# Kernel tuning notes

Hardware: AMD Instinct MI355X
Metric: run time of the kernel (lower is better)

The kernel has to match this reference:

```python
"""Hybrid chunk-causal streaming encoder trunk: DEPTH interleaved residual layers.

Layer i uses token mixer (i mod 2): 0 = Mamba-2 SSD mixer, 1 = differential attention.
Every layer is followed by a gated ConvFFN channel mixer. All sub-layers are pre-RMSNorm residual.

Inputs:
  x         (BATCH, SEQ, D_MODEL) float32  residual stream
  positions (BATCH, SEQ) int32             absolute frame positions (stream offset + index)
  plus per-layer parameters (see setup_inputs)
Output:
  (BATCH, SEQ, D_MODEL) float32
"""
import math
import jax, jax.numpy as jnp
from jax import lax

D_MODEL = 1024
BATCH = 8
SEQ = 2048
DEPTH = 4

CHUNK = 64
N_MIXERS = 2
N_SSD_LAYERS = (DEPTH + 1) // 2
N_ATTN_LAYERS = DEPTH // 2
EPS = 1e-6

SSD_EXPAND = 2
SSD_D_INNER = SSD_EXPAND * D_MODEL
SSD_HEAD_DIM = 64
SSD_HEADS = SSD_D_INNER // SSD_HEAD_DIM
SSD_GROUPS = 4
SSD_HEADS_PER_GROUP = SSD_HEADS // SSD_GROUPS
SSD_STATE = 128
SSD_CONV = 4
SSD_CONV_CH = SSD_D_INNER + 2 * SSD_GROUPS * SSD_STATE
SSD_IN = SSD_D_INNER + SSD_CONV_CH + SSD_HEADS

ATTN_HEADS = 8
ATTN_HEAD_DIM = D_MODEL // ATTN_HEADS // 2
ATTN_V_DIM = 2 * ATTN_HEAD_DIM
ATTN_IN = 3 * D_MODEL
ROPE_THETA = 500000.0
ROPE_DIM = ATTN_HEAD_DIM // 4
Q_BLOCK = 128

D_FF = 2816
FFN_CONV = 3


def rmsnorm(x, g):
    xf = x.astype(jnp.float32)
    y = xf * lax.rsqrt(jnp.mean(xf * xf, axis=-1, keepdims=True) + EPS)
    return (y * g).astype(x.dtype)


def causal_dwconv(x, w, b):
    k_width = w.shape[0]
    s = x.shape[1]
    xp = jnp.pad(x, ((0, 0), (k_width - 1, 0), (0, 0)))
    y = b
    for k in range(k_width):
        y = y + w[k] * xp[:, k:k + s]
    return y


def rope_tables(positions):
    inv_freq = ROPE_THETA ** (-jnp.arange(0, ROPE_DIM, 2, dtype=jnp.float32) / ROPE_DIM)
    ang = positions.astype(jnp.float32)[..., None] * inv_freq
    return jnp.cos(ang), jnp.sin(ang)


def apply_partial_rope(t, cos, sin):
    half = ROPE_DIM // 2
    c = cos[:, :, None, None, :]
    s = sin[:, :, None, None, :]
    tf = t.astype(jnp.float32)
    x1, x2, rest = tf[..., :half], tf[..., half:ROPE_DIM], tf[..., ROPE_DIM:]
    out = jnp.concatenate([x1 * c - x2 * s, x2 * c + x1 * s, rest], axis=-1)
    return out.astype(t.dtype)


def ssd_mixer(xn, in_w, conv_w, conv_b, dt_bias, a_log, d_skip, norm_g, out_w):
    b, s, _ = xn.shape
    nc = s // CHUNK
    G, R, P, N = SSD_GROUPS, SSD_HEADS_PER_GROUP, SSD_HEAD_DIM, SSD_STATE
    proj = xn @ in_w
    z = proj[..., :SSD_D_INNER]
    xbc = proj[..., SSD_D_INNER:SSD_D_INNER + SSD_CONV_CH]
    dt = proj[..., SSD_D_INNER + SSD_CONV_CH:]
    xbc = jax.nn.silu(causal_dwconv(xbc, conv_w, conv_b))
    xs = xbc[..., :SSD_D_INNER].reshape(b, nc, CHUNK, G, R, P)
    Bm = xbc[..., SSD_D_INNER:SSD_D_INNER + G * N].reshape(b, nc, CHUNK, G, N)
    Cm = xbc[..., SSD_D_INNER + G * N:].reshape(b, nc, CHUNK, G, N)
    dt = jax.nn.softplus(dt + dt_bias).reshape(b, nc, CHUNK, G, R)
    a = -jnp.exp(a_log).reshape(G, R)
    dA = (dt * a).transpose(0, 3, 4, 1, 2)
    x_dt = xs * dt[..., None]
    a_cs = jnp.cumsum(dA, axis=-1)
    seg = a_cs[..., :, None] - a_cs[..., None, :]
    tril = jnp.tril(jnp.ones((CHUNK, CHUNK), dtype=bool))
    lmat = jnp.where(tril, jnp.exp(jnp.where(tril, seg, -jnp.inf)), 0.0)
    cb = jnp.einsum("bclgn,bcsgn->bgcls", Cm, Bm)
    y_diag = jnp.einsum("bgrcls,bcsgrp->bclgrp", cb[:, :, None] * lmat, x_dt)
    decay = jnp.exp(a_cs[..., -1:] - a_cs)
    states = jnp.einsum("bclgn,bgrcl,bclgrp->cbgrpn", Bm, decay, x_dt)
    chunk_decay = jnp.exp(a_cs[..., -1]).transpose(3, 0, 1, 2)

    def step(h, inp):
        st, dec = inp
        return dec[..., None, None] * h + st, h

    _, h_in = lax.scan(step, jnp.zeros_like(states[0]), (states, chunk_decay))
    y_off = jnp.einsum("bclgn,cbgrpn,bgrcl->bclgrp", Cm, h_in, jnp.exp(a_cs))
    y = y_diag + y_off + xs * d_skip.reshape(G, R)[:, :, None]
    y = y.reshape(b, s, SSD_D_INNER)
    yg = (y * jax.nn.silu(z)).reshape(b, s, G, SSD_D_INNER // G)
    yg = rmsnorm(yg, 1.0).reshape(b, s, SSD_D_INNER) * norm_g
    return yg.astype(xn.dtype) @ out_w


def diff_attention(xn, cos, sin, in_w, q_norm_g, k_norm_g, lq1, lk1, lq2, lk2,
                   subln_g, out_w, lambda_init):
    b, s, _ = xn.shape
    H, HD = ATTN_HEADS, ATTN_HEAD_DIM
    proj = xn @ in_w
    q = proj[..., :D_MODEL].reshape(b, s, H, 2, HD)
    k = proj[..., D_MODEL:2 * D_MODEL].reshape(b, s, H, 2, HD)
    v = proj[..., 2 * D_MODEL:].reshape(b, s, H, ATTN_V_DIM)
    q = apply_partial_rope(rmsnorm(q, q_norm_g), cos, sin)
    k = apply_partial_rope(rmsnorm(k, k_norm_g), cos, sin)
    lam = (jnp.exp(jnp.sum(lq1.astype(jnp.float32) * lk1.astype(jnp.float32)))
           - jnp.exp(jnp.sum(lq2.astype(jnp.float32) * lk2.astype(jnp.float32)))
           + lambda_init)
    scale = 1.0 / math.sqrt(HD)
    outs = []
    for blk in range(s // Q_BLOCK):
        q0, q1 = blk * Q_BLOCK, (blk + 1) * Q_BLOCK
        qb = q[:, q0:q1]
        kc = k[:, :q1]
        vc = v[:, :q1]
        sc = jnp.einsum("bqhcd,bkhcd->bhcqk", qb, kc).astype(jnp.float32) * scale
        q_chunk = (q0 + jnp.arange(Q_BLOCK)) // CHUNK
        k_chunk = jnp.arange(q1) // CHUNK
        allowed = k_chunk[None, :] <= q_chunk[:, None]
        sc = jnp.where(allowed, sc, -jnp.inf)
        p = jax.nn.softmax(sc, axis=-1)
        attn = p[:, :, 0] - lam * p[:, :, 1]
        outs.append(jnp.einsum("bhqk,bkhe->bqhe", attn.astype(v.dtype), vc))
    o = jnp.concatenate(outs, axis=1)
    o = rmsnorm(o, subln_g) * (1.0 - lambda_init)
    return o.reshape(b, s, H * ATTN_V_DIM).astype(xn.dtype) @ out_w


def conv_ffn(xn, up_w, conv_w, conv_b, down_w):
    h = causal_dwconv(xn @ up_w, conv_w, conv_b)
    g, u = h[..., :D_FF], h[..., D_FF:]
    return (jax.nn.silu(g) * u) @ down_w


def setup_inputs(seed: int = 0) -> dict:
    key = jax.random.key(seed)
    ks = jax.random.split(key, 32)
    f32 = jnp.float32

    def nrm(k, shape, std):
        return jax.random.normal(k, shape, f32) * std

    def gain(k, shape):
        return 1.0 + 0.05 * jax.random.normal(k, shape, f32)

    out_scale = 1.0 / math.sqrt(2 * DEPTH)
    x = jax.random.normal(ks[0], (BATCH, SEQ, D_MODEL), f32)
    start = jax.random.randint(ks[1], (BATCH,), 0, 64) * CHUNK
    positions = (start[:, None] + jnp.arange(SEQ)[None, :]).astype(jnp.int32)
    dt0 = jnp.exp(jax.random.uniform(ks[6], (N_SSD_LAYERS, SSD_HEADS), f32,
                                     math.log(0.001), math.log(0.1)))
    return {
        "x": x,
        "positions": positions,
        "norm_mix_g": gain(ks[2], (DEPTH, D_MODEL)),
        "norm_ffn_g": gain(ks[3], (DEPTH, D_MODEL)),
        "ssd_in_w": nrm(ks[4], (N_SSD_LAYERS, D_MODEL, SSD_IN), D_MODEL ** -0.5),
        "ssd_conv_w": nrm(ks[5], (N_SSD_LAYERS, SSD_CONV, SSD_CONV_CH), SSD_CONV ** -0.5),
        "ssd_conv_b": nrm(ks[7], (N_SSD_LAYERS, SSD_CONV_CH), 0.02),
        "ssd_dt_bias": dt0 + jnp.log(-jnp.expm1(-dt0)),
        "ssd_a_log": jnp.log(jax.random.uniform(ks[8], (N_SSD_LAYERS, SSD_HEADS), f32, 1.0, 16.0)),
        "ssd_d": gain(ks[9], (N_SSD_LAYERS, SSD_HEADS)),
        "ssd_norm_g": gain(ks[10], (N_SSD_LAYERS, SSD_D_INNER)),
        "ssd_out_w": nrm(ks[11], (N_SSD_LAYERS, SSD_D_INNER, D_MODEL), SSD_D_INNER ** -0.5 * out_scale),
        "attn_in_w": nrm(ks[12], (N_ATTN_LAYERS, D_MODEL, ATTN_IN), D_MODEL ** -0.5),
        "attn_q_norm_g": gain(ks[13], (N_ATTN_LAYERS, ATTN_HEAD_DIM)),
        "attn_k_norm_g": gain(ks[14], (N_ATTN_LAYERS, ATTN_HEAD_DIM)),
        "attn_lq1": nrm(ks[15], (N_ATTN_LAYERS, ATTN_HEAD_DIM), 0.1),
        "attn_lk1": nrm(ks[16], (N_ATTN_LAYERS, ATTN_HEAD_DIM), 0.1),
        "attn_lq2": nrm(ks[17], (N_ATTN_LAYERS, ATTN_HEAD_DIM), 0.1),
        "attn_lk2": nrm(ks[18], (N_ATTN_LAYERS, ATTN_HEAD_DIM), 0.1),
        "attn_subln_g": gain(ks[19], (N_ATTN_LAYERS, ATTN_V_DIM)),
        "attn_out_w": nrm(ks[20], (N_ATTN_LAYERS, D_MODEL, D_MODEL), D_MODEL ** -0.5 * out_scale),
        "ffn_up_w": nrm(ks[21], (DEPTH, D_MODEL, 2 * D_FF), D_MODEL ** -0.5),
        "ffn_conv_w": nrm(ks[22], (DEPTH, FFN_CONV, 2 * D_FF), FFN_CONV ** -0.5),
        "ffn_conv_b": nrm(ks[23], (DEPTH, 2 * D_FF), 0.02),
        "ffn_down_w": nrm(ks[24], (DEPTH, D_FF, D_MODEL), D_FF ** -0.5 * out_scale),
    }


def reference(x, positions, norm_mix_g, norm_ffn_g,
              ssd_in_w, ssd_conv_w, ssd_conv_b, ssd_dt_bias, ssd_a_log, ssd_d,
              ssd_norm_g, ssd_out_w,
              attn_in_w, attn_q_norm_g, attn_k_norm_g, attn_lq1, attn_lk1,
              attn_lq2, attn_lk2, attn_subln_g, attn_out_w,
              ffn_up_w, ffn_conv_w, ffn_conv_b, ffn_down_w):
    cos, sin = rope_tables(positions)
    for i in range(DEPTH):
        j = i // N_MIXERS
        h = rmsnorm(x, norm_mix_g[i])
        if i % N_MIXERS == 0:
            x = x + ssd_mixer(h, ssd_in_w[j], ssd_conv_w[j], ssd_conv_b[j],
                              ssd_dt_bias[j], ssd_a_log[j], ssd_d[j],
                              ssd_norm_g[j], ssd_out_w[j])
        else:
            lambda_init = 0.8 - 0.6 * math.exp(-0.3 * i)
            x = x + diff_attention(h, cos, sin, attn_in_w[j], attn_q_norm_g[j],
                                   attn_k_norm_g[j], attn_lq1[j], attn_lk1[j],
                                   attn_lq2[j], attn_lk2[j], attn_subln_g[j],
                                   attn_out_w[j], lambda_init)
        h = rmsnorm(x, norm_ffn_g[i])
        x = x + conv_ffn(h, ffn_up_w[i], ffn_conv_w[i], ffn_conv_b[i], ffn_down_w[i])
    return x
```

## Files before the change

kernel.hip:

```cpp
#include <hip/hip_runtime.h>
#include <stdint.h>
#include <math.h>
#include <cstdio>
namespace pg8 {
#define PG8_LAS __attribute__((address_space(3)))
typedef unsigned short bf16_t;
typedef short bf16x8 __attribute__((ext_vector_type(8)));
typedef float f32x4 __attribute__((ext_vector_type(4)));
typedef unsigned u32x4 __attribute__((ext_vector_type(4)));
typedef unsigned u32x2 __attribute__((ext_vector_type(2)));
constexpr int BM = 256, BK = 64, HALF = 128, HTB = HALF * BK * 2  , STAGE_BYTES = 8 * HTB, NXCD = 8, WGM = 8;

__host__ __device__ __forceinline__ int lds_byte(int r, int c) { const int st = (r >> 4) * 2 + (c >> 5), rr = r & 15, cc = c & 31, ob = rr * 64 + cc * 2; return st * 1024 + (ob ^ (((ob >> 9) & 1) << 5)); }
__host__ __device__ __forceinline__ void stage_rc(int b, int& R, int& C) { const int st = b / 1024, sb = b % 1024, swz = sb ^ (((sb >> 9) & 1) << 5); R = (st >> 1) * 16 + swz / 64; C = (st & 1) * 32 + (swz % 64) / 2; }
__host__ __device__ __forceinline__ int perm32(int rho) { const int n = rho >> 4, i = rho & 15; return 8 * (i >> 2) + 4 * n + (i & 3); }

struct Unit { int pm, pn; };
struct Gemm { const bf16_t* A; const bf16_t* Bt; int lda, K, a_stride, a_off; };

struct StaticOrder {
    int nM, nN, nwg, G, c;
    __host__ __device__ void init(int nM_, int nN_, int G_, int c_) { nM = nM_; nN = nN_; nwg = nM * nN; G = G_; c = c_; }
    __host__ __device__ bool next(int i, Unit& u) const {
        const long L = (long)i * G + c; if (L >= nwg) return false;
        int wgid = (int)L; { const int q = nwg / NXCD, r = nwg % NXCD, xcd = wgid % NXCD, off = wgid / NXCD; wgid = (xcd < r ? xcd * (q + 1) : r * (q + 1) + (xcd - r) * q) + off; }
        const int nig = WGM * nN, gid = wgid / nig, fm = gid * WGM, gsz = (nM - fm) < WGM ? (nM - fm) : WGM;
        u.pm = fm + ((wgid % nig) % gsz); u.pn = (wgid % nig) / gsz; return true;
    }
};

__device__ __forceinline__ unsigned cvt_pk_bf16(float lo, float hi) { unsigned r; asm volatile("v_cvt_pk_bf16_f32 %0, %1, %2" : "=v"(r) : "v"(lo), "v"(hi)); return r; }

template <class Epi, class Sched>
__device__ __forceinline__ void gemm_phase(PG8_LAS unsigned char* lds, PG8_LAS unsigned char* elds, const Gemm g, const Sched& S, const Epi& E) {
    int tid = threadIdx.x; asm volatile("" : "+v"(tid));
    const int wid = __builtin_amdgcn_readfirstlane(tid >> 6), lane = tid & 63, wr = wid >> 2, wc = wid & 3, fr = lane & 15, fq = lane >> 4;
    const int K = g.K, nt = K / BK, lda = g.lda;
    unsigned voffA[2], voffB[2]; int aoff, boff;
#define PG8_LANECONST() do { int t_ = threadIdx.x; asm volatile("" : "+v"(t_)); const int fr_ = t_ & 15, fq_ = (t_ >> 4) & 3; \
        _Pragma("unroll") for (int i = 0; i < 2; ++i) { int R, C; stage_rc(t_ * 16 + i * 8192, R, C); const int Rb = Epi::PERM ? ((R & ~31) + perm32(R & 31)) : R; \
            const int Ra = Epi::ROWIL ? ((R & ~63) | ((R & 15) << 2) | ((R >> 4) & 3)) : R;     \
            voffA[i] = (unsigned)(Ra * lda + C) * 2u; voffB[i] = (unsigned)(Rb * K + C) * 2u; } \
        aoff = lds_byte(wr * 64 + fr_, fq_ * 8); boff = lds_byte(wc * 32 + fr_, fq_ * 8); } while (0)
    PG8_LANECONST();
    const size_t kstep = (size_t)(BK * 2);
    const size_t hstepA = (size_t)HALF * lda * 2, hstepB = (size_t)HALF * K * 2;
    const size_t tstepB = 2 * hstepB;
    const unsigned ldsw = (unsigned)wid * 1024u;
#define PG8_SA(b, h) (((b) * 2 + (h)) * HTB)
#define PG8_SB(b, h) ((4 + (b) * 2 + (h)) * HTB)
#define PG8_STAGE(bufoff, gbase, voff) do { _Pragma("unroll") for (int _i = 0; _i < 2; ++_i) \
        __builtin_amdgcn_global_load_lds((const unsigned*)((const char*)(gbase) + (voff)[_i]), (PG8_LAS unsigned*)(lds + (bufoff) + ldsw + _i * 8192), 16, 0, 0); } while (0)
#define PG8_LDA(dst, b, h) do { _Pragma("unroll") for (int m = 0; m < 4; ++m) _Pragma("unroll") for (int k = 0; k < 2; ++k) dst[m][k] = *(const PG8_LAS bf16x8*)(lds + PG8_SA(b, h) + aoff + m * 2048 + k * 1024); } while (0)
#define PG8_LDB(dst, b, h) do { _Pragma("unroll") for (int n = 0; n < 2; ++n) _Pragma("unroll") for (int k = 0; k < 2; ++k) dst[n][k] = *(const PG8_LAS bf16x8*)(lds + PG8_SB(b, h) + boff + n * 2048 + k * 1024); } while (0)
#define PG8_MMA(ai, bj, At, Bt) do { __builtin_amdgcn_s_setprio(1); _Pragma("unroll") for (int m = 0; m < 4; ++m) _Pragma("unroll") for (int n = 0; n < 2; ++n) _Pragma("unroll") for (int k = 0; k < 2; ++k) \
        acc[ai][bj][m][n] = __builtin_amdgcn_mfma_f32_16x16x32_bf16(Bt[n][k], At[m][k], acc[ai][bj][m][n], 0, 0, 0); __builtin_amdgcn_s_setprio(0); } while (0)
#define PG8_WAIT_V(n) asm volatile("s_waitcnt vmcnt(" #n ")" ::: "memory")
#define PG8_WAIT_L(n) asm volatile("s_waitcnt lgkmcnt(" #n ")" ::: "memory")
#define PG8_BAR __builtin_amdgcn_s_barrier()
#define PG8_SCHED __builtin_amdgcn_sched_barrier(0)
    Unit cur, nxt; int ui = 0;
    if (!S.next(0, cur)) return;
    if constexpr (Epi::KGROUP) E.unit_begin(cur, elds);
    float zf = 0.f; asm volatile("" : "+v"(zf));
    f32x4 acc[2][2][4][2];
#pragma unroll
    for (int a = 0; a < 2; ++a)
#pragma unroll
        for (int b = 0; b < 2; ++b)
#pragma unroll
            for (int m = 0; m < 4; ++m)
#pragma unroll
                for (int n = 0; n < 2; ++n) acc[a][b][m][n] = (f32x4){zf, zf, zf, zf};
    bf16x8 At[4][2], B0[2][2], B1[2][2];
    const char* cA = (const char*)g.A + ((long)cur.pm * g.a_stride + g.a_off) * (long)lda * 2; const char* cB = (const char*)g.Bt + (size_t)cur.pn * tstepB;
    PG8_STAGE(PG8_SB(0, 0), cB, voffB); PG8_STAGE(PG8_SB(0, 1), cB + hstepB, voffB); PG8_STAGE(PG8_SA(0, 0), cA, voffA); PG8_STAGE(PG8_SA(0, 1), cA + hstepA, voffA);
    if (wr == 1) PG8_BAR;
    PG8_WAIT_V(2); PG8_BAR;
    PG8_STAGE(PG8_SB(1, 0), cB + kstep, voffB); PG8_STAGE(PG8_SA(1, 0), cA + kstep, voffA); PG8_STAGE(PG8_SB(1, 1), cB + hstepB + kstep, voffB);
    PG8_WAIT_V(6); PG8_BAR;
    for (;;) {
        const bool has_next = S.next(ui + 1, nxt);
        const char* nA = has_next ? (const char*)g.A + ((long)nxt.pm * g.a_stride + g.a_off) * (long)lda * 2 : cA; const char* nB = has_next ? (const char*)g.Bt + (size_t)nxt.pn * tstepB : cB;
        for (int t = 0; t < nt; t += 2) {
            const bool last = (t == nt - 2);
            const char* a1 = cA + (size_t)(t + 1) * kstep;
            const char* a2 = last ? nA : cA + (size_t)(t + 2) * kstep; const char* b2 = last ? nB : cB + (size_t)(t + 2) * kstep;
            const char* a3 = a2 + kstep; const char* b3 = b2 + kstep;
            if constexpr (Epi::KGROUP) { if (t > 0 && (t & 7) == 0) E.kgroup(acc, t >> 3, wr, elds); }
            PG8_LDB(B0, 0, 0); PG8_LDB(B1, 0, 1); PG8_SCHED; PG8_LDA(At, 0, 0); PG8_STAGE(PG8_SA(1, 1), a1 + hstepA, voffA);
            PG8_WAIT_V(8); PG8_WAIT_L(0); PG8_BAR; PG8_MMA(0, 0, At, B0); PG8_MMA(0, 1, At, B1); PG8_BAR; PG8_SCHED;
            PG8_LDA(At, 0, 1); PG8_STAGE(PG8_SB(0, 0), b2, voffB); PG8_STAGE(PG8_SB(0, 1), b2 + hstepB, voffB); PG8_STAGE(PG8_SA(0, 0), a2, voffA);
            PG8_WAIT_V(8); PG8_WAIT_L(0); PG8_BAR; PG8_MMA(1, 0, At, B0); PG8_MMA(1, 1, At, B1); PG8_BAR; PG8_SCHED;
            PG8_LDB(B0, 1, 0); PG8_LDB(B1, 1, 1); PG8_SCHED; PG8_LDA(At, 1, 0); PG8_STAGE(PG8_SA(0, 1), a2 + hstepA, voffA);
            PG8_WAIT_V(8); PG8_WAIT_L(0); PG8_BAR; PG8_MMA(0, 0, At, B0); PG8_MMA(0, 1, At, B1); PG8_BAR; PG8_SCHED;
            PG8_LDA(At, 1, 1); PG8_STAGE(PG8_SB(1, 0), b3, voffB); PG8_STAGE(PG8_SB(1, 1), b3 + hstepB, voffB); PG8_STAGE(PG8_SA(1, 0), a3, voffA);
            PG8_WAIT_V(8); PG8_WAIT_L(0); PG8_BAR; PG8_MMA(1, 0, At, B0); PG8_MMA(1, 1, At, B1); PG8_BAR; PG8_SCHED;
        }
        if (wr == 0) PG8_BAR;
        E(acc, cur, wr, wc, elds);
        if (!has_next) break;
#pragma unroll
        for (int a = 0; a < 2; ++a)
#pragma unroll
            for (int b = 0; b < 2; ++b)
#pragma unroll
                for (int m = 0; m < 4; ++m)
#pragma unroll
                    for (int n = 0; n < 2; ++n) acc[a][b][m][n] = (f32x4){zf, zf, zf, zf};
        cur = nxt; cA = nA; cB = nB; ++ui;
        if constexpr (Epi::KGROUP) E.unit_begin(cur, elds);
        PG8_LANECONST();
        if (wr == 1) PG8_BAR;
    }
    PG8_WAIT_V(0);
    PG8_BAR;
#undef PG8_LANECONST
#undef PG8_SA
#undef PG8_SB
#undef PG8_STAGE
#undef PG8_LDA
#undef PG8_LDB
#undef PG8_MMA
}
}
namespace epi {
using pg8::f32x4; using pg8::u32x4; using pg8::u32x2; using pg8::bf16_t; using pg8::Unit; using pg8::cvt_pk_bf16;
constexpr int MROWS = 16384, DMODEL = 1024;
constexpr float EPS = 1e-6f;
#define EPI_LAS __attribute__((address_space(3)))

__device__ __forceinline__ float row_rstd(const float* ssq, int row) {
    const f32x4 a = *(const f32x4*)(ssq + (size_t)row * 4);
    const float s = (a[0] + a[1]) + (a[2] + a[3]);
    return 1.0f / sqrtf(s * (1.0f / DMODEL) + EPS);
}
template <int MSTEP> __device__ __forceinline__ void rstd8(const float* ssq, int row0, bool clamp, float (&rs)[2][4]) {
    f32x4 p[2][4];
#pragma unroll
    for (int ai = 0; ai < 2; ++ai)
#pragma unroll
        for (int m = 0; m < 4; ++m) { int row = row0 + ai * 128 + m * MSTEP; if (clamp) row = row < 0 ? 0 : (row >= MROWS ? MROWS - 1 : row); p[ai][m] = *(const f32x4*)(ssq + (size_t)row * 4); }
#pragma unroll
    for (int ai = 0; ai < 2; ++ai)
#pragma unroll
        for (int m = 0; m < 4; ++m) { const f32x4 a = p[ai][m]; rs[ai][m] = 1.0f / sqrtf(((a[0] + a[1]) + (a[2] + a[3])) * (1.0f / DMODEL) + EPS); }
}
template <int CTRL> __device__ __forceinline__ float dppf(float old, float src) {
    return __builtin_bit_cast(float, __builtin_amdgcn_update_dpp(__builtin_bit_cast(int, old), __builtin_bit_cast(int, src), CTRL, 0xF, 0xF, false));
}
template <int CTRL> __device__ __forceinline__ float dppa(float src) {
    return __builtin_bit_cast(float, __builtin_amdgcn_mov_dpp(__builtin_bit_cast(int, src), CTRL, 0xF, 0xF, true));
}
__device__ __forceinline__ f32x4 silu4(f32x4 v) {
    const f32x4 t = v * (-1.4426950408889634f); f32x4 e;
#pragma unroll
    for (int i = 0; i < 4; ++i) e[i] = __builtin_amdgcn_exp2f(t[i]);
    e = e + 1.0f;
#pragma unroll
    for (int i = 0; i < 4; ++i) e[i] = __builtin_amdgcn_rcpf(e[i]);
    return v * e;
}
template <int CTRL> __device__ __forceinline__ float dppz(float src) {
    return __builtin_bit_cast(float, __builtin_amdgcn_update_dpp(0, __builtin_bit_cast(int, src), CTRL, 0xF, 0xF, true));
}
__device__ __forceinline__ float silu_fast(float v) { return v * __builtin_amdgcn_rcpf(1.0f + __builtin_amdgcn_exp2f(-1.4426950408889634f * v)); }

struct EpiResidual {
    static constexpr bool PERM = false, ROWIL = false, KGROUP = false;
    const float* xin; float* xout; bf16_t* xb; float* ssq; int dry;
    __device__ __forceinline__ void operator()(f32x4 (&acc)[2][2][4][2], const Unit& u, int wr, int wc, EPI_LAS unsigned char* elds) const {
        int fr, fq; { int t_ = threadIdx.x; asm volatile("" : "+v"(t_)); fr = t_ & 15; fq = (t_ >> 4) & 3; }
        EPI_LAS float* P = (EPI_LAS float*)elds;
        const int col0 = u.pn * 256 + wc * 32 + 4 * fq;
#pragma unroll
        for (int ai = 0; ai < 2; ++ai) {
            f32x4 xv[4][2][2];
#pragma unroll
            for (int m = 0; m < 4; ++m)
#pragma unroll
                for (int bj = 0; bj < 2; ++bj)
#pragma unroll
                    for (int n = 0; n < 2; ++n) xv[m][bj][n] = *(const f32x4*)(xin + (size_t)(u.pm * 256 + ai * 128 + wr * 64 + m * 16 + fr) * DMODEL + col0 + bj * 128 + n * 16);
#pragma unroll
            for (int m = 0; m < 4; ++m) {
                const int row = u.pm * 256 + ai * 128 + wr * 64 + m * 16 + fr;
                const size_t off = (size_t)row * DMODEL + col0;
                float s = 0.f;
#pragma unroll
                for (int bj = 0; bj < 2; ++bj)
#pragma unroll
                    for (int n = 0; n < 2; ++n) {
                        const size_t o = off + bj * 128 + n * 16;
                        const f32x4 v = xv[m][bj][n] + acc[ai][bj][m][n];
                        if (!dry) *(f32x4*)(xout + o) = v;
                        u32x2 w; w.x = cvt_pk_bf16(v[0], v[1]); w.y = cvt_pk_bf16(v[2], v[3]);
                        *(u32x2*)(xb + o) = w;
                        s += (v[0] * v[0] + v[1] * v[1]) + (v[2] * v[2] + v[3] * v[3]);
                    }
                s += __shfl_xor(s, 16); s += __shfl_xor(s, 32);
                if (fq == 0) P[(ai * 128 + wr * 64 + m * 16 + fr) * 4 + wc] = s;
            }
            asm volatile("" ::: "memory");
        }
        asm volatile("s_waitcnt lgkmcnt(0)" ::: "memory"); __builtin_amdgcn_s_barrier(); asm volatile("" ::: "memory");
        { const int t = (wr * 4 + wc) * 64 + fq * 16 + fr; if (t < 256) { const f32x4 p = *(const EPI_LAS f32x4*)(P + t * 4); ssq[(size_t)(u.pm * 256 + t) * 4 + u.pn] = (p[0] + p[1]) + (p[2] + p[3]); } }
        asm volatile("s_waitcnt lgkmcnt(0)" ::: "memory"); __builtin_amdgcn_s_barrier(); asm volatile("" ::: "memory");
    }
};

struct EpiResidualG {
    static constexpr bool PERM = false, ROWIL = false, KGROUP = true;
    const float* xin; float* xout; bf16_t* xb; float* ssq; const float* ssqp; int dry;
    __device__ __forceinline__ void unit_begin(const Unit& u, EPI_LAS unsigned char* elds) const {
        int t = threadIdx.x; asm volatile("" : "+v"(t));
        if (t < 256) {
            const f32x4* p = (const f32x4*)(ssqp + (size_t)(u.pm * 256 + t) * 32);
            float r[4];
#pragma unroll
            for (int g = 0; g < 4; ++g) { const f32x4 a = p[2 * g], b = p[2 * g + 1]; r[g] = 1.0f / sqrtf((((a[0] + a[1]) + (a[2] + a[3])) + ((b[0] + b[1]) + (b[2] + b[3]))) * (1.0f / 512.0f) + EPS); }
            *(EPI_LAS f32x4*)(elds + 4096 + t * 16) = (f32x4){r[0] / r[1], r[1] / r[2], r[2] / r[3], r[3]};
        }
    }
    __device__ __forceinline__ void kgroup(f32x4 (&acc)[2][2][4][2], int g, int wr, EPI_LAS unsigned char* elds) const {
        int fr; { int t_ = threadIdx.x; asm volatile("" : "+v"(t_)); fr = t_ & 15; }
        const EPI_LAS float* RG = (const EPI_LAS float*)(elds + 4096) + (g - 1);
#pragma unroll
        for (int ai = 0; ai < 2; ++ai)
#pragma unroll
            for (int m = 0; m < 4; ++m) {
                const float f = RG[(ai * 128 + wr * 64 + m * 16 + fr) * 4];
#pragma unroll
                for (int bj = 0; bj < 2; ++bj) { acc[ai][bj][m][0] *= f; acc[ai][bj][m][1] *= f; }
            }
    }
    __device__ __forceinline__ void operator()(f32x4 (&acc)[2][2][4][2], const Unit& u, int wr, int wc, EPI_LAS unsigned char* elds) const {
        kgroup(acc, 4, wr, elds);
        const EpiResidual R{xin, xout, xb, ssq, dry};
        R(acc, u, wr, wc, elds);
    }
};

struct EpiSsdIn {
    static constexpr bool PERM = true, ROWIL = false, KGROUP = false;
    bf16_t* proj; float* dt; const float* dtbias; const float* ssq;
    __device__ __forceinline__ void operator()(f32x4 (&acc)[2][2][4][2], const Unit& u, int wr, int wc, EPI_LAS unsigned char*) const {
        int fr, fq; { int t_ = threadIdx.x; asm volatile("" : "+v"(t_)); fr = t_ & 15; fq = (t_ >> 4) & 3; }
        float rsv[2][4]; rstd8<16>(ssq, u.pm * 256 + wr * 64 + fr, false, rsv);
#pragma unroll
        for (int ai = 0; ai < 2; ++ai)
#pragma unroll
            for (int m = 0; m < 4; ++m) {
                const int row = u.pm * 256 + ai * 128 + wr * 64 + m * 16 + fr;
                const float rs = rsv[ai][m];
                if (u.pn < 20) {
#pragma unroll
                    for (int bj = 0; bj < 2; ++bj) {
                        const f32x4 v0 = acc[ai][bj][m][0] * rs, v1 = acc[ai][bj][m][1] * rs;
                        u32x4 w; w.x = cvt_pk_bf16(v0[0], v0[1]); w.y = cvt_pk_bf16(v0[2], v0[3]); w.z = cvt_pk_bf16(v1[0], v1[1]); w.w = cvt_pk_bf16(v1[2], v1[3]);
                        *(u32x4*)(proj + (size_t)row * 5120 + u.pn * 256 + bj * 128 + wc * 32 + 8 * fq) = w;
                    }
                } else if (wc == 0) {
#pragma unroll
                    for (int n = 0; n < 2; ++n) {
                        const int c = 8 * fq + 4 * n;
                        const f32x4 b = *(const f32x4*)(dtbias + c);
                        f32x4 v = acc[ai][0][m][n] * rs + b, o;
#pragma unroll
                        for (int e = 0; e < 4; ++e) o[e] = fmaxf(v[e], 0.f) + log1pf(expf(-fabsf(v[e])));
                        *(f32x4*)(dt + (size_t)row * 32 + c) = o;
                    }
                }
            }
    }
};

struct EpiQKV {
    static constexpr bool PERM = true, ROWIL = false, KGROUP = false;
    bf16_t* proj; const float* ssq; const float* qg; const float* kg; const float* rope;
    __device__ __forceinline__ void operator()(f32x4 (&acc)[2][2][4][2], const Unit& u, int wr, int wc, EPI_LAS unsigned char* elds) const {
        int fr, fq; { int t_ = threadIdx.x; asm volatile("" : "+v"(t_)); fr = t_ & 15; fq = (t_ >> 4) & 3; }
        EPI_LAS float* P = (EPI_LAS float*)elds;
        EPI_LAS f32x4* RT = (EPI_LAS f32x4*)(elds + 8192);
        const bool isqk = u.pn < 8;
        f32x4 rp_[2];
        const int t_id = (wr * 4 + wc) * 64 + fq * 16 + fr;
        if (isqk) {
#pragma unroll
            for (int i = 0; i < 2; ++i) rp_[i] = *(const f32x4*)(rope + (size_t)u.pm * 256 * 16 + (size_t)(t_id * 2 + i) * 4);
        }
        float rsv[2][4]; rstd8<16>(ssq, u.pm * 256 + wr * 64 + fr, false, rsv);
#pragma unroll
        for (int ai = 0; ai < 2; ++ai)
#pragma unroll
            for (int m = 0; m < 4; ++m) {
                const int trow = ai * 128 + wr * 64 + m * 16 + fr;
                const float rs = rsv[ai][m];
#pragma unroll
                for (int bj = 0; bj < 2; ++bj) {
                    acc[ai][bj][m][0] *= rs; acc[ai][bj][m][1] *= rs;
                    if (isqk) {
                        const f32x4 a = acc[ai][bj][m][0], b = acc[ai][bj][m][1];
                        float s = ((a[0] * a[0] + a[1] * a[1]) + (a[2] * a[2] + a[3] * a[3])) + ((b[0] * b[0] + b[1] * b[1]) + (b[2] * b[2] + b[3] * b[3]));
                        s += __shfl_xor(s, 16); s += __shfl_xor(s, 32);
                        if (fq == 0) P[trow * 8 + bj * 4 + wc] = s;
                    }
                }
            }
        if (isqk) { RT[t_id * 2] = rp_[0]; RT[t_id * 2 + 1] = rp_[1]; }
        if (isqk) {
            asm volatile("s_waitcnt lgkmcnt(0)" ::: "memory"); __builtin_amdgcn_s_barrier(); asm volatile("" ::: "memory");
            const float* g = (u.pn < 4) ? qg : kg;
            const int d0 = 32 * (wc & 1) + 8 * fq;
            const f32x4 g0 = *(const f32x4*)(g + d0), g1 = *(const f32x4*)(g + d0 + 4);
            const float qs = (u.pn < 4) ? (1.4426950408889634f * 0.125f) : 1.0f;
            const bool dorope = (wc & 1) == 0;
#pragma unroll
            for (int ai = 0; ai < 2; ++ai)
#pragma unroll
                for (int m = 0; m < 4; ++m) {
                    const int trow = ai * 128 + wr * 64 + m * 16 + fr;
                    const int row = u.pm * 256 + trow;
                    f32x4 c0 = {1.f, 1.f, 1.f, 1.f}, c1 = c0, s0 = {0.f, 0.f, 0.f, 0.f}, s1 = s0;
                    if (dorope && fq < 2) {
                        c0 = RT[trow * 4 + 0]; c1 = RT[trow * 4 + 1]; s0 = RT[trow * 4 + 2]; s1 = RT[trow * 4 + 3];
                        if (fq == 0) { s0 = -s0; s1 = -s1; }
                    }
#pragma unroll
                    for (int bj = 0; bj < 2; ++bj) {
                        const float tot = P[trow * 8 + bj * 4 + wc] + P[trow * 8 + bj * 4 + (wc ^ 1)];
                        const float nr = qs / sqrtf(tot * (1.0f / 64.0f) + EPS);
                        f32x4 v0 = acc[ai][bj][m][0] * g0 * nr, v1 = acc[ai][bj][m][1] * g1 * nr;
                        if (dorope) {
                            f32x4 o0, o1;
#pragma unroll
                            for (int e = 0; e < 4; ++e) { o0[e] = __shfl_xor(v0[e], 16); o1[e] = __shfl_xor(v1[e], 16); }
                            v0 = v0 * c0 + o0 * s0; v1 = v1 * c1 + o1 * s1;
                        }
                        u32x4 w; w.x = cvt_pk_bf16(v0[0], v0[1]); w.y = cvt_pk_bf16(v0[2], v0[3]); w.z = cvt_pk_bf16(v1[0], v1[1]); w.w = cvt_pk_bf16(v1[2], v1[3]);
                        *(u32x4*)(proj + (size_t)row * 3072 + u.pn * 256 + bj * 128 + wc * 32 + 8 * fq) = w;
                    }
                    asm volatile("" ::: "memory");
                }
            asm volatile("s_waitcnt lgkmcnt(0)" ::: "memory"); __builtin_amdgcn_s_barrier(); asm volatile("" ::: "memory");
        } else {
#pragma unroll
            for (int ai = 0; ai < 2; ++ai)
#pragma unroll
                for (int m = 0; m < 4; ++m) {
                    const int row = u.pm * 256 + ai * 128 + wr * 64 + m * 16 + fr;
#pragma unroll
                    for (int bj = 0; bj < 2; ++bj) {
                        const f32x4 v0 = acc[ai][bj][m][0], v1 = acc[ai][bj][m][1];
                        u32x4 w; w.x = cvt_pk_bf16(v0[0], v0[1]); w.y = cvt_pk_bf16(v0[2], v0[3]); w.z = cvt_pk_bf16(v1[0], v1[1]); w.w = cvt_pk_bf16(v1[2], v1[3]);
                        *(u32x4*)(proj + (size_t)row * 3072 + u.pn * 256 + bj * 128 + wc * 32 + 8 * fq) = w;
                    }
                }
        }
    }
};

struct EpiSsdConv {
    static constexpr bool PERM = true, ROWIL = true, KGROUP = false;
    bf16_t* zp; bf16_t* xbc; float* dt; const float* ssq; const float* cp;
    template <bool MASK>
    __device__ __forceinline__ void conv_body(f32x4 (&acc)[2][2][4][2], const Unit& u, int wr, int wc, int fr, int fq, const EPI_LAS f32x4* hb, int R0) const {
        bf16_t* const obase = (u.pn < 8) ? zp + u.pn * 256 : xbc + (u.pn - 8) * 256;
        const int old_ = (u.pn < 8) ? 2048 : 3072;
#pragma unroll
        for (int bj = 0; bj < 2; ++bj) {
            u32x2 keep[2][4];
#pragma unroll
            for (int n = 0; n < 2; ++n) {
                const int tc = bj * 128 + wc * 32 + 8 * fq + 4 * n;
                const EPI_LAS float* pt = (const EPI_LAS float*)((const EPI_LAS unsigned char*)hb + 12288) + tc;
                const f32x4 bb = *(const EPI_LAS f32x4*)pt, w0 = *(const EPI_LAS f32x4*)(pt + 256), w1 = *(const EPI_LAS f32x4*)(pt + 512), w2 = *(const EPI_LAS f32x4*)(pt + 768), w3 = *(const EPI_LAS f32x4*)(pt + 1024);
#pragma unroll
                for (int ai = 0; ai < 2; ++ai) {
                    f32x4 h1 = {0.f, 0.f, 0.f, 0.f}, h2 = h1, h3 = h1;
                    const int pwr = wr ^ 1, pai = (wr == 1) ? ai : ai - 1;
                    if (pai >= 0 && fr == 0) { const int idx = (((pwr * 2 + pai) * 4 + wc) * 3 * 4 + fq) * 4 + bj * 2 + n;
                        h1 = hb[idx]; h2 = hb[idx + 16]; h3 = hb[idx + 32]; }
                    const f32x4 v0 = acc[ai][bj][0][n], v1 = acc[ai][bj][1][n], v2 = acc[ai][bj][2][n], v3 = acc[ai][bj][3][n];
                    f32x4 p1, p2, p3;
#pragma unroll
                    for (int e = 0; e < 4; ++e) { p1[e] = dppf<0x111>(h1[e], v1[e]); p2[e] = dppf<0x111>(h2[e], v2[e]); p3[e] = dppf<0x111>(h3[e], v3[e]); }
#pragma unroll
                    for (int m = 0; m < 4; ++m) {
                        const int trow = ai * 128 + wr * 64 + 4 * fr + m, row = R0 + trow;
                        const f32x4 cv = (m == 0) ? v0 : (m == 1) ? v1 : (m == 2) ? v2 : v3;
                        f32x4 x1 = (m == 0) ? p3 : (m == 1) ? v0 : (m == 2) ? v1 : v2;
                        f32x4 x2 = (m == 0) ? p2 : (m == 1) ? p3 : (m == 2) ? v0 : v1;
                        f32x4 x3 = (m == 0) ? p1 : (m == 1) ? p2 : (m == 2) ? p3 : v0;
                        if (MASK) { const int ts = row & 2047; const f32x4 z4 = {0.f, 0.f, 0.f, 0.f}; if (ts < 1) x1 = z4; if (ts < 2) x2 = z4; if (ts < 3) x3 = z4; }
                        const bool valid = trow >= 3 && row < MROWS;
                        const f32x4 o = silu4(bb + w0 * x3 + w1 * x2 + w2 * x1 + w3 * cv);
                        if (n == 0) { keep[ai][m].x = cvt_pk_bf16(o[0], o[1]); keep[ai][m].y = cvt_pk_bf16(o[2], o[3]); }
                        else if (valid) {
                            u32x4 w; w.x = keep[ai][m].x; w.y = keep[ai][m].y; w.z = cvt_pk_bf16(o[0], o[1]); w.w = cvt_pk_bf16(o[2], o[3]);
                            *(u32x4*)(obase + (size_t)row * old_ + tc - 4) = w;
                        }
                    }
                    asm volatile("" ::: "memory");
                }
            }
        }
    }
    __device__ __forceinline__ void operator()(f32x4 (&acc)[2][2][4][2], const Unit& u, int wr, int wc, EPI_LAS unsigned char* elds) const {
        int fr, fq; { int t_ = threadIdx.x; asm volatile("" : "+v"(t_)); fr = t_ & 15; fq = (t_ >> 4) & 3; }
        const int R0 = u.pm * 253 - 3;
        EPI_LAS f32x4* hb = (EPI_LAS f32x4*)elds;
        const int t_id = (wr * 4 + wc) * 64 + fq * 16 + fr;
        f32x4 pld = {0.f, 0.f, 0.f, 0.f};
        if (t_id < 320) pld = *(const f32x4*)(cp + (size_t)(t_id >> 6) * 5376 + u.pn * 256 + (t_id & 63) * 4);
        { float rsv[2][4]; rstd8<1>(ssq, R0 + wr * 64 + 4 * fr, true, rsv);
#pragma unroll
          for (int ai = 0; ai < 2; ++ai)
#pragma unroll
            for (int m = 0; m < 4; ++m)
#pragma unroll
                for (int bj = 0; bj < 2; ++bj) { acc[ai][bj][m][0] *= rsv[ai][m]; acc[ai][bj][m][1] *= rsv[ai][m]; } }
        if (t_id < 320) *(EPI_LAS f32x4*)((EPI_LAS unsigned char*)hb + 12288 + t_id * 16) = pld;
        if (u.pn == 20) {
            if (wc == 0) {
#pragma unroll
                for (int ai = 0; ai < 2; ++ai)
#pragma unroll
                    for (int m = 0; m < 4; ++m) {
                        const int trow = ai * 128 + wr * 64 + 4 * fr + m, row = R0 + trow;
                        if (trow >= 3 && row < MROWS) {
#pragma unroll
                            for (int n = 0; n < 2; ++n) {
                                const int c = 8 * fq + 4 * n;
                                const f32x4 b = *(const f32x4*)(cp + 20 * 256 + c);
                                f32x4 v = acc[ai][0][m][n] + b, o;
#pragma unroll
                                for (int e = 0; e < 4; ++e) o[e] = fmaxf(v[e], 0.f) + log1pf(expf(-fabsf(v[e])));
                                *(f32x4*)(dt + (size_t)row * 32 + c) = o;
                            }
                        }
                    }
            }
            return;
        }
        if (fr == 15) {
#pragma unroll
            for (int ai = 0; ai < 2; ++ai)
#pragma unroll
                for (int m = 1; m < 4; ++m) {
                    const int idx = ((((wr * 2 + ai) * 4 + wc) * 3 + (m - 1)) * 4 + fq) * 4;
                    hb[idx + 0] = acc[ai][0][m][0]; hb[idx + 1] = acc[ai][0][m][1]; hb[idx + 2] = acc[ai][1][m][0]; hb[idx + 3] = acc[ai][1][m][1];
                }
        }
        asm volatile("s_waitcnt lgkmcnt(0)" ::: "memory"); __builtin_amdgcn_s_barrier(); asm volatile("" ::: "memory");
        const int tf = (u.pm * 253) & 2047;
        if (tf <= 2 || tf + 252 >= 2048) conv_body<true>(acc, u, wr, wc, fr, fq, hb, R0); else conv_body<false>(acc, u, wr, wc, fr, fq, hb, R0);
        asm volatile("s_waitcnt lgkmcnt(0)" ::: "memory"); __builtin_amdgcn_s_barrier(); asm volatile("" ::: "memory");
    }
};

struct EpiConvGate {
    static constexpr bool PERM = true, ROWIL = true, KGROUP = false;
    bf16_t* H; const float* ssq; const float* cw; const float* cb; int dry;
    template <bool MASK>
    __device__ __forceinline__ void body(f32x4 (&acc)[2][2][4][2], const Unit& u, int wr, int wc, int fr, int fq, const EPI_LAS f32x4* hb, int R0) const {
        constexpr int DFF = 2816;
        u32x2 keep[2][4];
#pragma unroll
        for (int n = 0; n < 2; ++n) {
            const int ch = u.pn * 128 + wc * 32 + 8 * fq + 4 * n;
            const EPI_LAS float* pt = (const EPI_LAS float*)((const EPI_LAS unsigned char*)hb + 8192) + wc * 32 + 8 * fq + 4 * n;
            const f32x4 bg = *(const EPI_LAS f32x4*)pt, bu = *(const EPI_LAS f32x4*)(pt + 128);
            const f32x4 w0g = *(const EPI_LAS f32x4*)(pt + 256), w0u = *(const EPI_LAS f32x4*)(pt + 384), w1g = *(const EPI_LAS f32x4*)(pt + 512), w1u = *(const EPI_LAS f32x4*)(pt + 640), w2g = *(const EPI_LAS f32x4*)(pt + 768), w2u = *(const EPI_LAS f32x4*)(pt + 896);
#pragma unroll
            for (int ai = 0; ai < 2; ++ai) {
                f32x4 hg2 = {0.f, 0.f, 0.f, 0.f}, hg3 = hg2, hu2 = hg2, hu3 = hg2;
                const int pwr = wr ^ 1, pai = (wr == 1) ? ai : ai - 1;
                if (pai >= 0 && fr == 0) { const int idx = (((pwr * 2 + pai) * 4 + wc) * 2 * 4 + fq) * 4;
                    hg2 = hb[idx + n]; hu2 = hb[idx + 2 + n]; hg3 = hb[idx + 16 + n]; hu3 = hb[idx + 16 + 2 + n]; }
                const f32x4 g0 = acc[ai][0][0][n], g1_ = acc[ai][0][1][n], g2_ = acc[ai][0][2][n], g3_ = acc[ai][0][3][n];
                const f32x4 u0 = acc[ai][1][0][n], u1_ = acc[ai][1][1][n], u2_ = acc[ai][1][2][n], u3_ = acc[ai][1][3][n];
                f32x4 pg2, pg3, pu2, pu3;
#pragma unroll
                for (int e = 0; e < 4; ++e) { pg2[e] = dppf<0x111>(hg2[e], g2_[e]); pg3[e] = dppf<0x111>(hg3[e], g3_[e]); pu2[e] = dppf<0x111>(hu2[e], u2_[e]); pu3[e] = dppf<0x111>(hu3[e], u3_[e]); }
#pragma unroll
                for (int m = 0; m < 4; ++m) {
                    const int trow = ai * 128 + wr * 64 + 4 * fr + m, row = R0 + trow;
                    const f32x4 cg = (m == 0) ? g0 : (m == 1) ? g1_ : (m == 2) ? g2_ : g3_, cu = (m == 0) ? u0 : (m == 1) ? u1_ : (m == 2) ? u2_ : u3_;
                    f32x4 xg1 = (m == 0) ? pg3 : (m == 1) ? g0 : (m == 2) ? g1_ : g2_, xg2 = (m == 0) ? pg2 : (m == 1) ? pg3 : (m == 2) ? g0 : g1_;
                    f32x4 xu1 = (m == 0) ? pu3 : (m == 1) ? u0 : (m == 2) ? u1_ : u2_, xu2 = (m == 0) ? pu2 : (m == 1) ? pu3 : (m == 2) ? u0 : u1_;
                    if (MASK) { const int ts = row & 2047; const f32x4 z4 = {0.f, 0.f, 0.f, 0.f}; if (ts < 1) { xg1 = z4; xu1 = z4; } if (ts < 2) { xg2 = z4; xu2 = z4; } }
                    const f32x4 gv = bg + w0g * xg2 + w1g * xg1 + w2g * cg;
                    const f32x4 uv = bu + w0u * xu2 + w1u * xu1 + w2u * cu;
                    const f32x4 o = silu4(gv) * uv;
                    if (n == 0) { keep[ai][m].x = cvt_pk_bf16(o[0], o[1]); keep[ai][m].y = cvt_pk_bf16(o[2], o[3]); }
                    else if (trow >= 2 && row < MROWS && !dry) {
                        u32x4 w; w.x = keep[ai][m].x; w.y = keep[ai][m].y; w.z = cvt_pk_bf16(o[0], o[1]); w.w = cvt_pk_bf16(o[2], o[3]);
                        *(u32x4*)(H + (size_t)row * DFF + ch - 4) = w;
                    }
                }
                asm volatile("" ::: "memory");
            }
        }
    }
    __device__ __forceinline__ void operator()(f32x4 (&acc)[2][2][4][2], const Unit& u, int wr, int wc, EPI_LAS unsigned char* elds) const {
        int fr, fq; { int t_ = threadIdx.x; asm volatile("" : "+v"(t_)); fr = t_ & 15; fq = (t_ >> 4) & 3; }
        const int R0 = u.pm * 254 - 2;
        EPI_LAS f32x4* hb = (EPI_LAS f32x4*)elds;
        const int t_id = (wr * 4 + wc) * 64 + fq * 16 + fr;
        f32x4 pld = {0.f, 0.f, 0.f, 0.f};
        if (t_id < 256) { const int k = t_id >> 5, c = u.pn * 128 + (t_id & 31) * 4; pld = *(const f32x4*)((k < 2 ? cb + k * 2816 : cw + (size_t)(k - 2) * 2816) + c); }
        { float rsv[2][4]; rstd8<1>(ssq, R0 + wr * 64 + 4 * fr, true, rsv);
#pragma unroll
          for (int ai = 0; ai < 2; ++ai)
#pragma unroll
            for (int m = 0; m < 4; ++m)
#pragma unroll
                for (int bj = 0; bj < 2; ++bj) { acc[ai][bj][m][0] *= rsv[ai][m]; acc[ai][bj][m][1] *= rsv[ai][m]; } }
        if (t_id < 256) *(EPI_LAS f32x4*)((EPI_LAS unsigned char*)hb + 8192 + t_id * 16) = pld;
        if (fr == 15) {
#pragma unroll
            for (int ai = 0; ai < 2; ++ai)
#pragma unroll
                for (int m = 2; m < 4; ++m) {
                    const int idx = ((((wr * 2 + ai) * 4 + wc) * 2 + (m - 2)) * 4 + fq) * 4;
                    hb[idx + 0] = acc[ai][0][m][0]; hb[idx + 1] = acc[ai][0][m][1]; hb[idx + 2] = acc[ai][1][m][0]; hb[idx + 3] = acc[ai][1][m][1];
                }
        }
        asm volatile("s_waitcnt lgkmcnt(0)" ::: "memory"); __builtin_amdgcn_s_barrier(); asm volatile("" ::: "memory");
        const int tf = (u.pm * 254) & 2047;
        if (dry < 2) { if (tf <= 1 || tf + 253 >= 2048) body<true>(acc, u, wr, wc, fr, fq, hb, R0); else body<false>(acc, u, wr, wc, fr, fq, hb, R0); }
        asm volatile("s_waitcnt lgkmcnt(0)" ::: "memory"); __builtin_amdgcn_s_barrier(); asm volatile("" ::: "memory");
    }
};
}
namespace attn {
using pg8::bf16_t; using pg8::bf16x8; using pg8::f32x4; using pg8::u32x4;
typedef float f32x16 __attribute__((ext_vector_type(16)));
typedef short s16x4 __attribute__((ext_vector_type(4)));
#define AT_LAS __attribute__((address_space(3)))
constexpr int LD = 3072, SEQ = 2048;
constexpr int KT_BYTES = 16384, VT_BYTES = 16384, STG = KT_BYTES + VT_BYTES;
constexpr int L_X = 0;
constexpr int L_WSF = 2 * STG;
constexpr int L_OST = L_WSF + 8 * 256;
constexpr int LDS_BYTES = L_OST + 4 * 8192;
__device__ __forceinline__ int crow(int r, int hi) { return (r & 3) + 8 * (r >> 2) + 4 * hi; }
__device__ __forceinline__ unsigned cvtpk(float lo, float hi) { typedef float f2 __attribute__((ext_vector_type(2))); typedef __bf16 b2 __attribute__((ext_vector_type(2))); f2 v = {lo, hi}; b2 b = __builtin_convertvector(v, b2); return __builtin_bit_cast(unsigned, b); }
__device__ __forceinline__ s16x4 vtr(const AT_LAS char* p) { typedef short v4 __attribute__((ext_vector_type(4))); return __builtin_bit_cast(s16x4, __builtin_amdgcn_ds_read_tr16_b64_v4i16((AT_LAS v4*)p)); }

struct Params { bf16_t* qkv; float mb; float lam; int dry; };

__device__ __forceinline__ void unit(const Params& P, int b, int h, int blk, AT_LAS char* lds) {
    int tid = threadIdx.x; asm volatile("" : "+v"(tid));
    const int lane = tid & 63, r32 = lane & 31, hi = lane >> 5;
    const int wid = __builtin_amdgcn_readfirstlane(tid >> 6), comp = wid >> 2, w4 = wid & 3;
    const size_t rowb = (size_t)b * SEQ;
    const int q0 = blk * 128;
    const int nt = 2 * blk + 2, my_nt = 2 * blk + (w4 >> 1) + 1;
    const bf16_t* Kg = P.qkv + rowb * LD + 1024 + h * 128;
    const bf16_t* Vg = P.qkv + rowb * LD + 2048 + h * 128;
    u32x4 kreg[2], vreg[2];
    int kdst[2], vdst[2];
#pragma unroll
    for (int i = 0; i < 2; ++i) {
        const int p = tid + 512 * i, key = p >> 4, c16 = p & 15;
        kdst[i] = key * 256 + ((c16 ^ (key & 15)) << 4);
        vdst[i] = KT_BYTES + (c16 >> 2) * 4096 + (key >> 4) * 1024 + ((key >> 3) & 1) * 512 + (key & 7) * 64 + (c16 & 3) * 16;
    }
#define AT_LOAD(t) do { _Pragma("unroll") for (int i = 0; i < 2; ++i) { const int p = tid + 512 * i, key = p >> 4, c16 = p & 15; const size_t go = (size_t)((t) * 64 + key) * LD + c16 * 8; \
        kreg[i] = *(const u32x4*)(Kg + go); vreg[i] = *(const u32x4*)(Vg + go); } } while (0)
#define AT_STORE(s) do { _Pragma("unroll") for (int i = 0; i < 2; ++i) { *(AT_LAS u32x4*)(lds + (s) * STG + kdst[i]) = kreg[i]; *(AT_LAS u32x4*)(lds + (s) * STG + vdst[i]) = vreg[i]; } } while (0)
    AT_LOAD(0);
    bf16x8 qr[4];
    {
        const bf16_t* Qw = P.qkv + (rowb + q0 + w4 * 32 + r32) * LD + h * 128 + comp * 64 + hi * 8;
#pragma unroll
        for (int d0 = 0; d0 < 4; ++d0) qr[d0] = *(const bf16x8*)(Qw + d0 * 16);
    }
    AT_STORE(0);
    __syncthreads();
    f32x16 o[4];
#pragma unroll
    for (int i = 0; i < 4; ++i)
#pragma unroll
        for (int r = 0; r < 16; ++r) o[i][r] = 0.f;
    float lsum = 0.f;
    f32x16 negm;
#pragma unroll
    for (int r = 0; r < 16; ++r) negm[r] = -P.mb;
    const int kbase = r32 * 256, ksw = r32 & 15;
    const int vbase = KT_BYTES + ((lane >> 4) & 1) * 32 + (lane & 3) * 8 + (4 * hi + ((lane & 15) >> 2)) * 64;
    for (int t = 0; t < nt; ++t) {
        const int s = t & 1;
        if (t + 1 < nt) AT_LOAD(t + 1);
        if (t < my_nt) {
            const AT_LAS char* st = lds + s * STG;
            bf16x8 kf[8];
#pragma unroll
            for (int d0 = 0; d0 < 4; ++d0) {
                const int ch = comp * 8 + 2 * d0 + hi;
                kf[2 * d0] = *(const AT_LAS bf16x8*)(st + kbase + ((ch ^ ksw) << 4));
                kf[2 * d0 + 1] = *(const AT_LAS bf16x8*)(st + kbase + 32 * 256 + ((ch ^ ksw) << 4));
            }
            s16x4 vlo[2][4], vhi[2][4];
#define AT_VLOAD(bk, buf) do { _Pragma("unroll") for (int ks = 0; ks < 4; ++ks) { vlo[buf][ks] = vtr(st + vbase + (bk) * 4096 + ks * 1024); vhi[buf][ks] = vtr(st + vbase + (bk) * 4096 + ks * 1024 + 512); } } while (0)
            AT_VLOAD(0, 0);
            __builtin_amdgcn_sched_barrier(0);
            f32x16 p0 = negm, p1 = negm;
#pragma unroll
            for (int d0 = 0; d0 < 4; ++d0) {
                p0 = __builtin_amdgcn_mfma_f32_32x32x16_bf16(kf[2 * d0], qr[d0], p0, 0, 0, 0);
                p1 = __builtin_amdgcn_mfma_f32_32x32x16_bf16(kf[2 * d0 + 1], qr[d0], p1, 0, 0, 0);
            }
            __builtin_amdgcn_sched_barrier(0);
            AT_VLOAD(1, 1);
            __builtin_amdgcn_sched_barrier(0);
            float sacc0 = 0.f, sacc1 = 0.f;
#pragma unroll
            for (int r = 0; r < 16; ++r) { p0[r] = __builtin_amdgcn_exp2f(p0[r]); p1[r] = __builtin_amdgcn_exp2f(p1[r]); sacc0 += p0[r]; sacc1 += p1[r]; }
            lsum += sacc0 + sacc1;
            u32x4 pw[4];
#pragma unroll
            for (int j = 0; j < 4; ++j) { pw[0][j] = cvtpk(p0[2 * j], p0[2 * j + 1]); pw[1][j] = cvtpk(p0[8 + 2 * j], p0[8 + 2 * j + 1]); pw[2][j] = cvtpk(p1[2 * j], p1[2 * j + 1]); pw[3][j] = cvtpk(p1[8 + 2 * j], p1[8 + 2 * j + 1]); }
#define AT_PV(bk, buf) do { _Pragma("unroll") for (int ks = 0; ks < 4; ++ks) { \
                const bf16x8 vf = {vlo[buf][ks][0], vlo[buf][ks][1], vlo[buf][ks][2], vlo[buf][ks][3], vhi[buf][ks][0], vhi[buf][ks][1], vhi[buf][ks][2], vhi[buf][ks][3]}; \
                o[bk] = __builtin_amdgcn_mfma_f32_32x32x16_bf16(__builtin_bit_cast(bf16x8, pw[ks]), vf, o[bk], 0, 0, 0); } } while (0)
            __builtin_amdgcn_sched_barrier(0);
            AT_PV(0, 0); __builtin_amdgcn_sched_barrier(0); AT_VLOAD(2, 0); __builtin_amdgcn_sched_barrier(0);
            AT_PV(1, 1); __builtin_amdgcn_sched_barrier(0); AT_VLOAD(3, 1); __builtin_amdgcn_sched_barrier(0);
            AT_PV(2, 0);
            AT_PV(3, 1);
#undef AT_VLOAD
#undef AT_PV
        }
        if (t + 1 < nt) AT_STORE(s ^ 1);
        __syncthreads();
    }
    lsum += __shfl_xor(lsum, 32);
    AT_LAS float* wsf = (AT_LAS float*)(lds + L_WSF) + wid * 64;
    if (hi == 0) wsf[r32] = lsum;
    asm volatile("s_waitcnt lgkmcnt(0)" ::: "memory");
    float rl[16];
    const float sc = comp ? P.lam : 1.0f;
#pragma unroll
    for (int r = 0; r < 16; ++r) rl[r] = sc * __builtin_amdgcn_rcpf(wsf[crow(r, hi)]);
    AT_LAS float* X = (AT_LAS float*)(lds + L_X) + w4 * 4096 + lane;
    if (comp == 1) {
#pragma unroll
        for (int bk = 0; bk < 4; ++bk)
#pragma unroll
            for (int r = 0; r < 16; ++r) X[(bk * 16 + r) * 64] = o[bk][r] * rl[r];
    }
    __syncthreads();
    if (comp == 0) {
        float ss[16];
#pragma unroll
        for (int r = 0; r < 16; ++r) ss[r] = 0.f;
#pragma unroll
        for (int bk = 0; bk < 4; ++bk)
#pragma unroll
            for (int r = 0; r < 16; ++r) { const float v = o[bk][r] * rl[r] - X[(bk * 16 + r) * 64]; o[bk][r] = v; ss[r] += v * v; }
#pragma unroll
        for (int r = 0; r < 16; ++r) {
            float s = ss[r];
            s += __shfl_xor(s, 1); s += __shfl_xor(s, 2); s += __shfl_xor(s, 4); s += __shfl_xor(s, 8); s += __shfl_xor(s, 16);
            ss[r] = 1.0f / sqrtf(s * (1.0f / 128.0f) + 1e-6f);
        }
        AT_LAS bf16_t* stg = (AT_LAS bf16_t*)(lds + L_OST) + w4 * 4096;
#pragma unroll
        for (int bk = 0; bk < 4; ++bk)
#pragma unroll
            for (int r = 0; r < 16; ++r) { const float v = o[bk][r] * ss[r]; stg[crow(r, hi) * 128 + bk * 32 + r32] = (bf16_t)(cvtpk(v, 0.f) & 0xffffu); }
        asm volatile("s_waitcnt lgkmcnt(0)" ::: "memory");
        bf16_t* Ow = P.qkv + (rowb + q0 + w4 * 32) * LD + h * 128;
#pragma unroll
        for (int i = 0; i < 8; ++i) { const int row = i * 4 + (lane >> 4), c = lane & 15; const u32x4 v = *(const AT_LAS u32x4*)(stg + row * 128 + c * 8); if (!P.dry) *(u32x4*)(Ow + (size_t)row * LD + c * 8) = v; }
    }
    __syncthreads();
#undef AT_LOAD
#undef AT_STORE
}
}
namespace scan {
using pg8::bf16_t; using pg8::bf16x8; using pg8::f32x4; using pg8::u32x4; using pg8::u32x2;
typedef float f32x16 __attribute__((ext_vector_type(16)));
#define SC_LAS __attribute__((address_space(3)))
#define SC_BAR() do { asm volatile("s_waitcnt lgkmcnt(0)" ::: "memory"); __builtin_amdgcn_s_barrier(); asm volatile("" ::: "memory"); } while (0)
constexpr int SEQ = 2048, CH = 64;
constexpr int L_C = 0;
constexpr int L_B = 16384;
constexpr int L_XD = 32768;
constexpr int L_XW = 40960;
constexpr int L_G = 49152;
constexpr int L_H = 57344;
constexpr int L_Y = 73728;
constexpr int L_S = L_Y + 64 * 68 * 4;
constexpr int LDS_BYTES = L_S + 32 * 1024;
__device__ __forceinline__ unsigned cvtpk(float lo, float hi) { typedef float f2 __attribute__((ext_vector_type(2))); typedef __bf16 b2 __attribute__((ext_vector_type(2))); f2 v = {lo, hi}; b2 b = __builtin_convertvector(v, b2); return __builtin_bit_cast(unsigned, b); }
typedef short s16x4 __attribute__((ext_vector_type(4)));
__device__ __forceinline__ s16x4 vtr(const SC_LAS char* p) { typedef short v4 __attribute__((ext_vector_type(4))); return __builtin_bit_cast(s16x4, __builtin_amdgcn_ds_read_tr16_b64_v4i16((SC_LAS v4*)p)); }
__device__ __forceinline__ float lo16(unsigned w) { return __builtin_bit_cast(float, w << 16); }
__device__ __forceinline__ float hi16(unsigned w) { return __builtin_bit_cast(float, w & 0xffff0000u); }
__device__ __forceinline__ int img_off(int l) { return (l >> 4) * 1024 + ((l >> 3) & 1) * 512 + (l & 7) * 64; }

struct Params { const bf16_t* xbc; bf16_t* zp; const float* dt; const float* a_log; const float* dskip; float* ssqp; int dry; };

__device__ __forceinline__ void unit(const Params& P, int b, int h, SC_LAS char* lds) {
    int tid = threadIdx.x; asm volatile("" : "+v"(tid));
    const int wid = __builtin_amdgcn_readfirstlane(tid >> 6);
    const int g = h >> 3;
    const size_t rowb = (size_t)b * SEQ;
    const float a_h = -expf(P.a_log[h]), dsk = P.dskip[h];
    unsigned zu = 0u; asm volatile("" : "+v"(zu));
    {
        const int lane_ = tid & 63;
#pragma unroll
        for (int q = 0; q < 4; ++q) {
            const int cc = wid * 4 + q;
            const float dtv = P.dt[(rowb + cc * 64 + lane_) * 32 + h];
            float acs = dtv * a_h;
#pragma unroll
            for (int o = 1; o < 64; o <<= 1) { const float up = __shfl_up(acs, o); if (lane_ >= o) acs += up; }
            const float last = __shfl(acs, 63);
            SC_LAS float* sc = (SC_LAS float*)(lds + L_S) + cc * 256;
            sc[lane_] = dtv; sc[64 + lane_] = acs; sc[128 + lane_] = __expf(last - acs); sc[192 + lane_] = __expf(acs);
        }
    }
    for (int i = tid; i < 16384 / 16; i += 512) *(SC_LAS u32x4*)(lds + L_H + i * 16) = (u32x4){zu, zu, zu, zu};
    f32x16 hacc0, hacc1;
#pragma unroll
    for (int r = 0; r < 16; ++r) { hacc0[r] = 0.f; hacc1[r] = 0.f; }
    const int tid0 = tid;
    u32x4 xr, zr, br[2], cr[2];
#define SC_LOAD(t0_, XR, ZR) do { const int t_ = tid0; const size_t r1 = rowb + (t0_) + (t_ >> 3); \
        XR = *(const u32x4*)(P.xbc + r1 * 3072 + h * 64 + (t_ & 7) * 8); ZR = *(const u32x4*)(P.zp + r1 * 2048 + h * 64 + (t_ & 7) * 8); \
        _Pragma("unroll") for (int i = 0; i < 2; ++i) { const int p_ = t_ + 512 * i; const size_t r2 = rowb + (t0_) + (p_ >> 4); \
            br[i] = *(const u32x4*)(P.xbc + r2 * 3072 + 2048 + g * 128 + (p_ & 15) * 8); cr[i] = *(const u32x4*)(P.xbc + r2 * 3072 + 2560 + g * 128 + (p_ & 15) * 8); } } while (0)
    SC_LOAD(0, xr, zr);
    __syncthreads();
    for (int c = 0; c < SEQ / CH; ++c) {
        const int t0 = c * CH;
        int tid = tid0; asm volatile("" : "+v"(tid));
        const int lane = tid & 63, r32 = lane & 31, hi = lane >> 5, fr = lane & 15, fq = lane >> 4;
        const int orow = tid >> 3, ocg = tid & 7;
        SC_LAS float* s_dt = (SC_LAS float*)(lds + L_S) + c * 256; SC_LAS float* s_acs = s_dt + 64; SC_LAS float* s_dec = s_dt + 128; SC_LAS float* s_ea = s_dt + 192;
        {
            const float d = s_dt[orow], dd = d * s_dec[orow];
            u32x4 w1, w2;
#pragma unroll
            for (int i = 0; i < 4; ++i) { const float a = lo16(xr[i]), bq = hi16(xr[i]); w1[i] = cvtpk(a * d, bq * d); w2[i] = cvtpk(a * dd, bq * dd); }
            const int off = (ocg >> 2) * 4096 + img_off(orow) + (ocg & 3) * 16;
            *(SC_LAS u32x4*)(lds + L_XD + off) = w1; *(SC_LAS u32x4*)(lds + L_XW + off) = w2;
#pragma unroll
            for (int i = 0; i < 2; ++i) { const int p = tid + 512 * i, l = p >> 4, c16 = p & 15;
                *(SC_LAS u32x4*)(lds + L_B + (c16 >> 2) * 4096 + img_off(l) + (c16 & 3) * 16) = br[i];
                *(SC_LAS u32x4*)(lds + L_C + l * 256 + ((c16 ^ (l & 15)) << 4)) = cr[i]; }
        }
        const u32x4 xcur = xr, zcur = zr;
        if (c + 1 < SEQ / CH) SC_LOAD(t0 + CH, xr, zr);
        SC_BAR();
        f32x16 yacc;
#pragma unroll
        for (int r = 0; r < 16; ++r) yacc[r] = 0.f;
        const int yli = (wid >> 1) & 1, ypi = wid & 1;
        if (wid < 3) {
            const int si = (wid == 2) ? 1 : 0, li = (wid == 0) ? 0 : 1;
            const int srow = 32 * si + r32, lrow = 32 * li + r32;
            f32x16 cb;
#pragma unroll
            for (int r = 0; r < 16; ++r) cb[r] = 0.f;
            bf16x8 fa[8], fb[8];
#pragma unroll
            for (int ks = 0; ks < 8; ++ks) {
                const int chk = 2 * ks + hi;
                fa[ks] = *(const SC_LAS bf16x8*)(lds + L_B + (chk >> 2) * 4096 + img_off(srow) + (chk & 3) * 16);
                fb[ks] = *(const SC_LAS bf16x8*)(lds + L_C + lrow * 256 + ((chk ^ (lrow & 15)) << 4));
            }
            __builtin_amdgcn_sched_barrier(0);
#pragma unroll
            for (int ks = 0; ks < 8; ++ks) cb = __builtin_amdgcn_mfma_f32_32x32x16_bf16(fa[ks], fb[ks], cb, 0, 0, 0);
            const float al = s_acs[lrow];
#pragma unroll
            for (int q4 = 0; q4 < 4; ++q4) {
                const int s0 = 32 * si + 8 * q4 + 4 * hi;
                float gv[4];
#pragma unroll
                for (int e = 0; e < 4; ++e) { const int sidx = s0 + e; gv[e] = (sidx <= lrow) ? cb[4 * q4 + e] * __expf(al - s_acs[sidx]) : 0.f; }
                u32x2 w; w.x = cvtpk(gv[0], gv[1]); w.y = cvtpk(gv[2], gv[3]);
                *(SC_LAS u32x2*)(lds + L_G + lrow * 128 + (((s0 >> 3) ^ (lrow & 7)) << 4) + (s0 & 7) * 2) = w;
            }
        } else if (wid >= 4) {
            const int lrow = 32 * yli + r32, prow = 32 * ypi + r32;
            bf16x8 fa[8], fb[8];
#pragma unroll
            for (int ks = 0; ks < 8; ++ks) {
                const int chk = 2 * ks + hi;
                fa[ks] = *(const SC_LAS bf16x8*)(lds + L_C + lrow * 256 + ((chk ^ (lrow & 15)) << 4));
                fb[ks] = *(const SC_LAS bf16x8*)(lds + L_H + prow * 256 + ((chk ^ (prow & 15)) << 4));
            }
            __builtin_amdgcn_sched_barrier(0);
#pragma unroll
            for (int ks = 0; ks < 8; ++ks) yacc = __builtin_amdgcn_mfma_f32_32x32x16_bf16(fa[ks], fb[ks], yacc, 0, 0, 0);
        }
        SC_BAR();
        if (wid >= 4) {
#pragma unroll
            for (int r = 0; r < 16; ++r) yacc[r] *= s_ea[32 * yli + (r & 3) + 8 * (r >> 2) + 4 * hi];
            const int lrow = 32 * yli + r32;
            const int tbn = ((lane >> 4) & 1) * 32 + (lane & 3) * 8 + hi * 512 + ((lane & 15) >> 2) * 64;
            bf16x8 ga[4]; s16x4 xb0[4], xb1[4];
#pragma unroll
            for (int ks = 0; ks < 4; ++ks) {
                const int chk = 2 * ks + hi;
                ga[ks] = *(const SC_LAS bf16x8*)(lds + L_G + lrow * 128 + ((chk ^ (lrow & 7)) << 4));
                xb0[ks] = vtr(lds + L_XD + ypi * 4096 + ks * 1024 + tbn); xb1[ks] = vtr(lds + L_XD + ypi * 4096 + ks * 1024 + tbn + 256);
            }
            __builtin_amdgcn_sched_barrier(0);
#pragma unroll
            for (int ks = 0; ks < 4; ++ks) {
                if (ks < 2 * (yli + 1)) {
                    const bf16x8 bb = {xb0[ks][0], xb0[ks][1], xb0[ks][2], xb0[ks][3], xb1[ks][0], xb1[ks][1], xb1[ks][2], xb1[ks][3]};
                    yacc = __builtin_amdgcn_mfma_f32_32x32x16_bf16(ga[ks], bb, yacc, 0, 0, 0);
                }
            }
#pragma unroll
            for (int r = 0; r < 16; ++r) ((SC_LAS float*)(lds + L_Y))[(32 * yli + (r & 3) + 8 * (r >> 2) + 4 * hi) * 68 + 32 * ypi + r32] = yacc[r];
        } else {
            const float cd = __expf(s_acs[63]);
#pragma unroll
            for (int r = 0; r < 16; ++r) { hacc0[r] *= cd; hacc1[r] *= cd; }
            const int tb = ((lane >> 4) & 1) * 32 + (lane & 3) * 8 + (4 * hi + ((lane & 15) >> 2)) * 64;
            s16x4 a0[4], a1[4], b0[4], b1[4], c0[4], c1[4];
#pragma unroll
            for (int ks = 0; ks < 4; ++ks) {
                a0[ks] = vtr(lds + L_B + wid * 4096 + ks * 1024 + tb); a1[ks] = vtr(lds + L_B + wid * 4096 + ks * 1024 + 512 + tb);
                b0[ks] = vtr(lds + L_XW + ks * 1024 + tb); b1[ks] = vtr(lds + L_XW + ks * 1024 + 512 + tb);
                c0[ks] = vtr(lds + L_XW + 4096 + ks * 1024 + tb); c1[ks] = vtr(lds + L_XW + 4096 + ks * 1024 + 512 + tb);
            }
            __builtin_amdgcn_sched_barrier(0);
#pragma unroll
            for (int ks = 0; ks < 4; ++ks) {
                const bf16x8 a = {a0[ks][0], a0[ks][1], a0[ks][2], a0[ks][3], a1[ks][0], a1[ks][1], a1[ks][2], a1[ks][3]};
                const bf16x8 bb = {b0[ks][0], b0[ks][1], b0[ks][2], b0[ks][3], b1[ks][0], b1[ks][1], b1[ks][2], b1[ks][3]};
                const bf16x8 cc = {c0[ks][0], c0[ks][1], c0[ks][2], c0[ks][3], c1[ks][0], c1[ks][1], c1[ks][2], c1[ks][3]};
                hacc0 = __builtin_amdgcn_mfma_f32_32x32x16_bf16(a, bb, hacc0, 0, 0, 0);
                hacc1 = __builtin_amdgcn_mfma_f32_32x32x16_bf16(a, cc, hacc1, 0, 0, 0);
            }
#pragma unroll
            for (int q4 = 0; q4 < 4; ++q4) {
                const int n0 = 32 * wid + 8 * q4 + 4 * hi;
                u32x2 w0, w1; w0.x = cvtpk(hacc0[4 * q4 + 0], hacc0[4 * q4 + 1]); w0.y = cvtpk(hacc0[4 * q4 + 2], hacc0[4 * q4 + 3]);
                w1.x = cvtpk(hacc1[4 * q4 + 0], hacc1[4 * q4 + 1]); w1.y = cvtpk(hacc1[4 * q4 + 2], hacc1[4 * q4 + 3]);
                *(SC_LAS u32x2*)(lds + L_H + r32 * 256 + (((n0 >> 3) ^ (r32 & 15)) << 4) + (n0 & 7) * 2) = w0;
                *(SC_LAS u32x2*)(lds + L_H + (32 + r32) * 256 + (((n0 >> 3) ^ (r32 & 15)) << 4) + (n0 & 7) * 2) = w1;
            }
        }
        SC_BAR();
        {
            const SC_LAS float* yr = (const SC_LAS float*)(lds + L_Y) + orow * 68 + ocg * 8;
            const f32x4 y0 = *(const SC_LAS f32x4*)yr, y1 = *(const SC_LAS f32x4*)(yr + 4);
            float yv[8];
#pragma unroll
            for (int i = 0; i < 4; ++i) {
                const float ya = (i < 2) ? y0[2 * i] : y1[2 * i - 4], yb = (i < 2) ? y0[2 * i + 1] : y1[2 * i - 3];
                yv[2 * i] = (ya + dsk * lo16(xcur[i])) * lo16(zcur[i]); yv[2 * i + 1] = (yb + dsk * hi16(xcur[i])) * hi16(zcur[i]);
            }
            float ss = 0.f;
#pragma unroll
            for (int i = 0; i < 8; ++i) ss += yv[i] * yv[i];
            ss += __shfl_xor(ss, 1); ss += __shfl_xor(ss, 2); ss += __shfl_xor(ss, 4);
            if (ocg == 0) P.ssqp[(rowb + t0 + orow) * 32 + h] = ss;
            u32x4 w; w.x = cvtpk(yv[0], yv[1]); w.y = cvtpk(yv[2], yv[3]); w.z = cvtpk(yv[4], yv[5]); w.w = cvtpk(yv[6], yv[7]);
            if (!P.dry) *(u32x4*)(P.zp + (rowb + t0 + orow) * 2048 + h * 64 + ocg * 8) = w;
        }
    }
    __syncthreads();
#undef SC_LOAD
}
}
namespace mk {
#define GAS __attribute__((address_space(1)))
#define LAS __attribute__((address_space(3)))
typedef unsigned short bf16;
typedef unsigned v4u __attribute__((ext_vector_type(4)));
typedef float f32x4 __attribute__((ext_vector_type(4)));
typedef GAS unsigned gu32;
#define RLX_AGENT __ATOMIC_RELAXED, __HIP_MEMORY_SCOPE_AGENT
constexpr int NWAVES = 8;
constexpr int M = 16384, D = 1024, SEQ = 2048, NB = 8;
constexpr int SSD_NP = 5376, SSD_IN = 5152, SSD_DI = 2048, SSD_LD = 5120;
constexpr int AT_IN = 3072, DFF = 2816;
constexpr size_t MiB = 1u << 20;
constexpr size_t WS_CTL = 0, CTL_ZERO_BYTES = 64 * 1024;
constexpr size_t WS_CONST = 64 * 1024;
constexpr size_t WS_SSQ = 1 * MiB;
constexpr size_t WS_ROPE = 2 * MiB;
constexpr size_t WS_DT = 3 * MiB;
constexpr size_t WS_SSQP = 5 * MiB;
constexpr size_t WS_CP = 1 * MiB + 512 * 1024;
constexpr size_t WS_W = 7 * MiB;
constexpr size_t W_SSD_IN = 0, W_SSD_IN_SZ = (size_t)SSD_NP * D * 2;
constexpr size_t W_SSD_OUT = W_SSD_IN + 2 * W_SSD_IN_SZ, W_SSD_OUT_SZ = (size_t)D * SSD_DI * 2;
constexpr size_t W_AT_IN = W_SSD_OUT + 2 * W_SSD_OUT_SZ, W_AT_IN_SZ = (size_t)AT_IN * D * 2;
constexpr size_t W_AT_OUT = W_AT_IN + 2 * W_AT_IN_SZ, W_AT_OUT_SZ = (size_t)D * D * 2;
constexpr size_t W_UP = W_AT_OUT + 2 * W_AT_OUT_SZ, W_UP_SZ = (size_t)2 * DFF * D * 2;
constexpr size_t W_DOWN = W_UP + 4 * W_UP_SZ, W_DOWN_SZ = (size_t)D * DFF * 2;
constexpr size_t W_TOTAL = W_DOWN + 4 * W_DOWN_SZ;
constexpr size_t WS_XB = ((WS_W + W_TOTAL + MiB - 1) / MiB) * MiB;
constexpr size_t XB_PAD_FRONT = 4 * D * 2, XB_BYTES = (size_t)(M + 260) * D * 2;
constexpr size_t WS_BIG = ((WS_XB + XB_BYTES + MiB - 1) / MiB) * MiB;
constexpr size_t BIG_BYTES = (size_t)M * SSD_LD * 2;
constexpr size_t WS_DBG = WS_BIG + BIG_BYTES;
constexpr size_t WS_END = WS_DBG;
static_assert(WS_END <= 352 * MiB, "workspace map exceeds the guaranteed 352 MiB");
constexpr int CW_BAR = 1024;
constexpr int RING_BYTES = 131072, EPI_OFF = RING_BYTES, EPI_BYTES = 26624, MISC_OFF = EPI_OFF + EPI_BYTES;
constexpr int LDS_BYTES = 158720;
static_assert(MISC_OFF + 1024 <= LDS_BYTES && attn::LDS_BYTES <= RING_BYTES && scan::LDS_BYTES <= RING_BYTES, "LDS map");

#define LDS_WAIT() asm volatile("s_waitcnt lgkmcnt(0)" ::: "memory")
__device__ __forceinline__ unsigned f2bf(float f) { unsigned u = __builtin_bit_cast(unsigned, f); return (u + 0x7fffu + ((u >> 16) & 1u)) >> 16; }
__device__ __forceinline__ unsigned pk2(float lo, float hi) { return f2bf(lo) | (f2bf(hi) << 16); }

#define XB_TMO      128
#define XB_XCNT(j)  (256  + 64 * (j))
#define XB_XSUB(j)  (1280 + 64 * (j))
#define XB_XGEN(j)  (2304 + 64 * (j))
#define XB_TOP      3328
#define XB_TOPGEN   3392
#define XCD_BAR_WORDS 3456
#define XB_SPIN_CAP (1u << 20)
__device__ __forceinline__ unsigned xb_ld(unsigned* p)              { return __hip_atomic_load(p, __ATOMIC_RELAXED, __HIP_MEMORY_SCOPE_AGENT); }
__device__ __forceinline__ unsigned xb_add(unsigned* p, unsigned v) { return __hip_atomic_fetch_add(p, v, __ATOMIC_RELAXED, __HIP_MEMORY_SCOPE_AGENT); }
__device__ __forceinline__ unsigned xb_xcc_id() { return (unsigned)__builtin_amdgcn_s_getreg((3 << 11) | 20) & 0xFu; }
#define XB_SPIN(cond, bar) do { unsigned _sp = 0; while (cond) { __builtin_amdgcn_s_sleep(1); \
    if ((++_sp & 255u) == 0u) { if (xb_ld(&(bar)[XB_TMO])) break; if (_sp > XB_SPIN_CAP) { atomicAdd(&(bar)[XB_TMO], 1u); break; } } } } while (0)
struct XcdBarrier { unsigned* bar; unsigned x; volatile LAS unsigned* st; };
__device__ __forceinline__ XcdBarrier xcd_barrier_post(unsigned* bar, volatile LAS unsigned* st) {
    XcdBarrier b; b.bar = bar; b.x = xb_xcc_id(); b.st = st;
    if (threadIdx.x == 0) (void)xb_add(&bar[XB_XCNT(b.x)], 1u);
    return b;
}
__device__ __forceinline__ void xcd_barrier_complete(unsigned* bar, unsigned x, unsigned& nloc, unsigned& nx) {
    const unsigned G = gridDim.x * gridDim.y * gridDim.z;
    unsigned sum, cnt, mine, sp = 0u;
    for (;;) {
        sum = 0u; cnt = 0u; mine = 0u;
#pragma unroll
        for (unsigned j = 0; j < 16; ++j) { const unsigned c = xb_ld(&bar[XB_XCNT(j)]); sum += c; cnt += (c > 0u) ? 1u : 0u; mine = (j == x) ? c : mine; }
        if (sum == G) break;
        __builtin_amdgcn_s_sleep(1);
        if ((++sp & 255u) == 0u) { if (xb_ld(&bar[XB_TMO])) break; if (sp > XB_SPIN_CAP) { atomicAdd(&bar[XB_TMO], 1u); break; } }
    }
    nloc = mine > 0u ? mine : 1u; nx = cnt > 0u ? cnt : 1u;
}
__device__ __forceinline__ void xcd_barrier(const XcdBarrier& b) {
    asm volatile("s_waitcnt vmcnt(0)" ::: "memory");
    __syncthreads();
    if (threadIdx.x == 0) {
        unsigned* bar = b.bar; asm volatile("" : "+s"(bar));
        __builtin_amdgcn_s_waitcnt(0);
        unsigned nloc = b.st[0], nx = b.st[1];
        if (nloc == 0u) { xcd_barrier_complete(bar, b.x, nloc, nx); b.st[0] = nloc; b.st[1] = nx; }
        const unsigned old = xb_add(&bar[XB_XSUB(b.x)], 1u);
        const unsigned gen = old / nloc;
        if (old + 1u == (gen + 1u) * nloc) {
            __builtin_amdgcn_fence(__ATOMIC_RELEASE, "agent");
            asm volatile("s_waitcnt vmcnt(0)" ::: "memory");
            const unsigned og = xb_add(&bar[XB_TOP], 1u);
            const unsigned tg = og / nx;
            if (og + 1u == (tg + 1u) * nx) xb_add(&bar[XB_TOPGEN], 1u);
            else XB_SPIN(xb_ld(&bar[XB_TOPGEN]) == tg, bar);
            __builtin_amdgcn_fence(__ATOMIC_ACQUIRE, "agent");
            xb_add(&bar[XB_XGEN(b.x)], 1u);
            asm volatile("s_waitcnt vmcnt(0)" ::: "memory");
        } else {
            XB_SPIN(xb_ld(&bar[XB_XGEN(b.x)]) == gen, bar);
            __builtin_amdgcn_fence(__ATOMIC_ACQUIRE, "agent");
            asm volatile("s_waitcnt vmcnt(0)" ::: "memory");
        }
    }
    __syncthreads();
}

__device__ __forceinline__ unsigned long long ldarg(LAS unsigned long long* AP, int i) {
    asm volatile("" : "+s"(i));
    const unsigned long long v = AP[i];
    return ((unsigned long long)(unsigned)__builtin_amdgcn_readfirstlane((int)(v >> 32)) << 32) | (unsigned long long)(unsigned)__builtin_amdgcn_readfirstlane((int)v);
}
struct Args { const void* in[25]; float* out; unsigned char* ws; int ph_lo, ph_hi; int dbg, pad; };

__device__ __forceinline__ float wave_sum(float v) {
#pragma unroll
    for (int o = 1; o < 64; o <<= 1) v += __shfl_xor(v, o);
    return v;
}
template <class RowMap>
__device__ __forceinline__ void transpose_item(const float* W, int K, int N, const float* gain, int gmask, float gscale, bf16* WT, const RowMap& rm, LAS float* scr, int item, int item2, int lane) {
    const int nblk = N / 32, rs = lane >> 3, c4 = lane & 7, c = lane & 7;
    f32x4 va[8], vb[8]; float ga[8], gb[8];
    const int kA = 64 * (item / nblk), nA = 32 * (item % nblk);
    const int it2 = item2 < 0 ? item : item2; const int kB = 64 * (it2 / nblk), nB = 32 * (it2 % nblk);
#pragma unroll
    for (int i = 0; i < 8; ++i) { const int kk = 8 * i + rs; va[i] = *(const f32x4*)(W + (size_t)(kA + kk) * N + nA + 4 * c4); ga[i] = gain ? gain[(kA + kk) & gmask] * gscale : 1.0f; }
    if (item2 >= 0) {
#pragma unroll
        for (int i = 0; i < 8; ++i) { const int kk = 8 * i + rs; vb[i] = *(const f32x4*)(W + (size_t)(kB + kk) * N + nB + 4 * c4); gb[i] = gain ? gain[(kB + kk) & gmask] * gscale : 1.0f; }
    }
#pragma unroll
    for (int h = 0; h < 2; ++h) {
        if (h == 1 && item2 < 0) break;
        const int k0 = h ? kB : kA, n0 = h ? nB : nA;
#pragma unroll
        for (int i = 0; i < 8; ++i) { const int kk = 8 * i + rs; LAS float* d = scr + kk * 33 + 4 * c4; const f32x4 v = h ? vb[i] : va[i]; const float g = h ? gb[i] : ga[i]; d[0] = v[0] * g; d[1] = v[1] * g; d[2] = v[2] * g; d[3] = v[3] * g; }
        LDS_WAIT(); asm volatile("" ::: "memory");
#pragma unroll
        for (int j = 0; j < 4; ++j) { const int n = (lane >> 3) + 8 * j; const LAS float* sp = scr + (8 * c) * 33 + n;
            v4u o; o.x = pk2(sp[0 * 33], sp[1 * 33]); o.y = pk2(sp[2 * 33], sp[3 * 33]); o.z = pk2(sp[4 * 33], sp[5 * 33]); o.w = pk2(sp[6 * 33], sp[7 * 33]);
            *(GAS v4u*)(WT + (size_t)rm(n0 + n) * K + k0 + 8 * c) = o; }
        LDS_WAIT(); asm volatile("" ::: "memory");
    }
}
struct RowId { __device__ __forceinline__ int operator()(int n) const { return n; } };
struct RowUp { __device__ __forceinline__ int operator()(int n) const { const int u = n >= DFF, ch = u ? n - DFF : n; return (ch >> 7) * 256 + u * 128 + (ch & 127); } };

__global__ void __launch_bounds__(NWAVES * 64, 2) mega_fwd(Args args) {
    extern __shared__ __attribute__((aligned(16))) unsigned char lds_raw[];
    LAS unsigned char* lds = (LAS unsigned char*)lds_raw;
    volatile LAS unsigned* MISC = (volatile LAS unsigned*)(lds + MISC_OFF);
    const int G = gridDim.x; const int bx = blockIdx.x; const int vcu = (G % 8 == 0) ? (bx % 8) * (G / 8) + bx / 8 : bx;
    gu32* ctl = (gu32*)(args.ws + WS_CTL);
    if (threadIdx.x < 64) MISC[threadIdx.x] = 0u;
    __syncthreads();
    XcdBarrier bar = xcd_barrier_post((unsigned*)ctl + CW_BAR, MISC + 8);
#define GRID_BAR() xcd_barrier(bar)
    LAS unsigned long long* AP = (LAS unsigned long long*)(lds + MISC_OFF + 256);
    if (threadIdx.x < 27) AP[threadIdx.x] = ((const unsigned long long*)&args)[threadIdx.x];
    __syncthreads();
#define ARGP(T, i) ((T)(GAS void*)ldarg(AP, i))
#define x_in   ARGP(const float*, 0)
#define pos    ARGP(const int*, 1)
#define nmg    ARGP(const float*, 2)
#define nfg    ARGP(const float*, 3)
#define s_inw  ARGP(const float*, 4)
#define s_cw   ARGP(const float*, 5)
#define s_cb   ARGP(const float*, 6)
#define s_dtb  ARGP(const float*, 7)
#define s_alog ARGP(const float*, 8)
#define s_d    ARGP(const float*, 9)
#define s_ng   ARGP(const float*, 10)
#define s_ow   ARGP(const float*, 11)
#define a_inw  ARGP(const float*, 12)
#define a_qg   ARGP(const float*, 13)
#define a_kg   ARGP(const float*, 14)
#define a_lq1  ARGP(const float*, 15)
#define a_lk1  ARGP(const float*, 16)
#define a_lq2  ARGP(const float*, 17)
#define a_lk2  ARGP(const float*, 18)
#define a_sg   ARGP(const float*, 19)
#define a_ow   ARGP(const float*, 20)
#define f_uw   ARGP(const float*, 21)
#define f_cw   ARGP(const float*, 22)
#define f_cb   ARGP(const float*, 23)
#define f_dw   ARGP(const float*, 24)
#define xout   ARGP(float*, 25)
#define ws     ARGP(unsigned char*, 26)
#define cst    ((float*)(ws + WS_CONST))
#define SSQ    ((float*)(ws + WS_SSQ))
#define ROPE   ((float*)(ws + WS_ROPE))
#define DT     ((float*)(ws + WS_DT))
#define SSQP   ((float*)(ws + WS_SSQP))
#define Wb     ((bf16*)(ws + WS_W))
#define XB     ((bf16*)(ws + WS_XB + XB_PAD_FRONT))
#define BIG    ((bf16*)(ws + WS_BIG))
#define CPT    ((float*)(ws + WS_CP))
#define ZPL    ((bf16*)(ws + WS_BIG))
#define XBCPL  ((bf16*)(ws + WS_BIG + (size_t)M * SSD_DI * 2))
#define CONV_MATRIX(kind_, idx_, worker_, nworkers_) do { \
        int tid_ = threadIdx.x; asm volatile("" : "+v"(tid_)); const int lane_ = tid_ & 63, wave_ = __builtin_amdgcn_readfirstlane(tid_ >> 6); \
        LAS float* scr_ = (LAS float*)(lds + wave_ * 16384); const int j_ = (idx_); \
        constexpr int I_SI = (D / 64) * (SSD_IN / 32), I_SO = (SSD_DI / 64) * (D / 32), I_AI = (D / 64) * (AT_IN / 32), I_AO = (D / 64) * (D / 32), I_UP = (D / 64) * (2 * DFF / 32), I_DN = (DFF / 64) * (D / 32); \
        if ((kind_) == 0) { for (int it = (worker_); it < I_SI; it += 2 * (nworkers_)) transpose_item(s_inw + (size_t)j_ * D * SSD_IN, D, SSD_IN, nmg + (2 * j_) * D, 1023, 1.0f, (bf16*)((char*)Wb + W_SSD_IN + j_ * W_SSD_IN_SZ), RowId(), scr_, it, (it + (nworkers_) < I_SI) ? it + (nworkers_) : -1, lane_); \
            v4u* p_ = (v4u*)((char*)Wb + W_SSD_IN + j_ * W_SSD_IN_SZ + (size_t)SSD_IN * D * 2); const int n16_ = (SSD_NP - SSD_IN) * D * 2 / 16; \
            unsigned z_ = 0u; asm volatile("" : "+v"(z_)); for (int i = (worker_) * 64 + lane_; i < n16_; i += (nworkers_) * 64) p_[i] = (v4u){z_, z_, z_, z_}; } \
        else if ((kind_) == 1) { for (int it = (worker_); it < I_SO; it += 2 * (nworkers_)) transpose_item(s_ow + (size_t)j_ * SSD_DI * D, SSD_DI, D, s_ng + j_ * SSD_DI, 2047, 1.0f, (bf16*)((char*)Wb + W_SSD_OUT + j_ * W_SSD_OUT_SZ), RowId(), scr_, it, (it + (nworkers_) < I_SO) ? it + (nworkers_) : -1, lane_); } \
        else if ((kind_) == 2) { for (int it = (worker_); it < I_AI; it += 2 * (nworkers_)) transpose_item(a_inw + (size_t)j_ * D * AT_IN, D, AT_IN, nmg + (2 * j_ + 1) * D, 1023, 1.0f, (bf16*)((char*)Wb + W_AT_IN + j_ * W_AT_IN_SZ), RowId(), scr_, it, (it + (nworkers_) < I_AI) ? it + (nworkers_) : -1, lane_); } \
        else if ((kind_) == 3) { const float li_ = 0.8f - 0.6f * expf(-0.3f * (float)(2 * j_ + 1)); \
            for (int it = (worker_); it < I_AO; it += 2 * (nworkers_)) transpose_item(a_ow + (size_t)j_ * D * D, D, D, a_sg + j_ * 128, 127, 1.0f - li_, (bf16*)((char*)Wb + W_AT_OUT + j_ * W_AT_OUT_SZ), RowId(), scr_, it, (it + (nworkers_) < I_AO) ? it + (nworkers_) : -1, lane_); } \
        else if ((kind_) == 4) { for (int it = (worker_); it < I_UP; it += 2 * (nworkers_)) transpose_item(f_uw + (size_t)j_ * D * 2 * DFF, D, 2 * DFF, nfg + j_ * D, 1023, 1.0f, (bf16*)((char*)Wb + W_UP + j_ * W_UP_SZ), RowUp(), scr_, it, (it + (nworkers_) < I_UP) ? it + (nworkers_) : -1, lane_); } \
        else { for (int it = (worker_); it < I_DN; it += 2 * (nworkers_)) transpose_item(f_dw + (size_t)j_ * DFF * D, DFF, D, nullptr, 0, 1.0f, (bf16*)((char*)Wb + W_DOWN + j_ * W_DOWN_SZ), RowId(), scr_, it, (it + (nworkers_) < I_DN) ? it + (nworkers_) : -1, lane_); } \
    } while (0)
#define RUN_FILL(fid_, nwg_) do { const int idle0_ = (nwg_) % G; if (bx >= idle0_ && idle0_ > 0) { \
        const int wk_ = (bx - idle0_) * NWAVES + __builtin_amdgcn_readfirstlane((int)threadIdx.x >> 6), nwk_ = (G - idle0_) * NWAVES; \
          \
        unsigned long long code_ = (fid_) == 0 ? 0xff3020504010ull : (fid_) == 1 ? 0xff5141ull : (fid_) == 2 ? 0xff1101ull : (fid_) == 3 ? 0xff31215242ull : 0xff5343ull; \
        for (;;) { const int e_ = (int)(code_ & 0xffu); if (e_ == 0xff) break; code_ >>= 8; CONV_MATRIX(e_ >> 4, e_ & 15, wk_, nwk_); } } } while (0)
    const int lo = args.ph_lo, hi = args.ph_hi;
    int phase = 0;
#define IN_PHASE() (phase >= lo && phase < hi)
#define END_PHASE(ty) do { if (IN_PHASE() && phase + 1 < hi) GRID_BAR(); ++phase; } while (0)
#ifndef PROBE_EPI_MODE
#define PROBE_EPI_MODE 0
#endif
#ifdef PROBE_DUP
#define REP_BEGIN(ty) _Pragma("unroll") for (int rep_ = ((ty) == PROBE_DUP ? 0 : 1); rep_ < 2; ++rep_) { const int dry = (rep_ == 0);
#define REP_END() if (dry) GRID_BAR(); }
#else
#define REP_BEGIN(ty) { const int dry = 0;
#define REP_END() }
#endif

    if (IN_PHASE()) { REP_BEGIN(0)
        int tid = threadIdx.x; asm volatile("" : "+v"(tid));
        const int lane = tid & 63, wave = __builtin_amdgcn_readfirstlane(tid >> 6);
        LAS float* scr = (LAS float*)(lds + wave * 16384);
        const int gw = vcu * NWAVES + wave, NGW = G * NWAVES;
        CONV_MATRIX(0, 0, gw, NGW);
        { unsigned z_ = 0u; asm volatile("" : "+v"(z_));
          v4u* p = (v4u*)(ws + WS_XB); for (int i = vcu * 512 + tid; i < (int)(XB_PAD_FRONT / 16); i += G * 512) p[i] = (v4u){z_, z_, z_, z_};
          v4u* q = (v4u*)((char*)XB + (size_t)M * D * 2); for (int i = vcu * 512 + tid; i < 256 * D * 2 / 16; i += G * 512) q[i] = (v4u){z_, z_, z_, z_}; }
        for (int m = gw; m < M; m += NGW) {
            const f32x4* xr = (const f32x4*)(x_in + (size_t)m * D) + lane; float s = 0.f;
            unsigned long long* o8 = (unsigned long long*)(XB + (size_t)m * D) + lane;
#pragma unroll
            for (int j = 0; j < 4; ++j) { const f32x4 v = xr[64 * j]; s += (v[0] * v[0] + v[1] * v[1]) + (v[2] * v[2] + v[3] * v[3]); o8[64 * j] = (unsigned long long)pk2(v[0], v[1]) | ((unsigned long long)pk2(v[2], v[3]) << 32); }
            s = wave_sum(s);
            if (lane < 4) SSQ[(size_t)m * 4 + lane] = (lane == 0) ? s : 0.f;
            if (lane >= 16 && lane < 32) { const int i = lane & 7; const float invf = powf(500000.0f, -(float)(2 * i) / 16.0f); const float ang = (float)pos[m] * invf; ROPE[(size_t)m * 16 + (lane - 16)] = (lane < 24) ? cosf(ang) : sinf(ang); }
        }
        for (int i = vcu * 512 + tid; i < 2 * SSD_NP; i += G * 512) {
            const int j = i / SSD_NP, c = i % SSD_NP; float pb = 0.f, p0 = 0.f, p1 = 0.f, p2 = 0.f, p3 = 0.f;
            if (c < 2048) p3 = 1.f;
            else if (c < 5120) { const int ch = c - 2048; const float* w = s_cw + (size_t)j * 4 * 3072; pb = s_cb[(size_t)j * 3072 + ch]; p0 = w[ch]; p1 = w[3072 + ch]; p2 = w[2 * 3072 + ch]; p3 = w[3 * 3072 + ch]; }
            else if (c < 5152) { pb = s_dtb[j * 32 + (c - 5120)]; p3 = 1.f; }
            float* t = CPT + (size_t)j * 5 * SSD_NP; t[c] = pb; t[SSD_NP + c] = p0; t[2 * SSD_NP + c] = p1; t[3 * SSD_NP + c] = p2; t[4 * SSD_NP + c] = p3;
        }
        if (bx == 0 && wave == 0) {
            for (int j = 0; j < 2; ++j) {
                float mq = fabsf(a_qg[j * 64 + lane]), mkk = fabsf(a_kg[j * 64 + lane]);
                float d1 = a_lq1[j * 64 + lane] * a_lk1[j * 64 + lane], d2 = a_lq2[j * 64 + lane] * a_lk2[j * 64 + lane];
#pragma unroll
                for (int o = 1; o < 64; o <<= 1) { mq = fmaxf(mq, __shfl_xor(mq, o)); mkk = fmaxf(mkk, __shfl_xor(mkk, o)); d1 += __shfl_xor(d1, o); d2 += __shfl_xor(d2, o); }
                const float li = 0.8f - 0.6f * expf(-0.3f * (float)(2 * j + 1));
                if (lane == 0) { cst[j] = mq * mkk * 64.0f * 0.125f * 1.4426950408889634f * 1.002f + 0.01f; cst[2 + j] = expf(d1) - expf(d2) + li; }
            }
        }
    REP_END() }
    END_PHASE(0);

    for (int layer = 0; layer < 4; ++layer) {
        const int j = layer >> 1;
        const float* xsrc = (layer == 0) ? x_in : xout;
        if ((layer & 1) == 0) {
            if (IN_PHASE()) { REP_BEGIN(1)
                pg8::Gemm g{XB, (const bf16*)((const char*)Wb + W_SSD_IN + j * W_SSD_IN_SZ), D, D, 253, -3};
                pg8::StaticOrder S; S.init(65, SSD_NP / 256, G, bx);
                epi::EpiSsdConv E{ZPL, XBCPL, DT, SSQ, CPT + (size_t)j * 5 * SSD_NP};
                pg8::gemm_phase(lds, lds + EPI_OFF, g, S, E);
                RUN_FILL(layer == 0 ? 0 : 3, 65 * (SSD_NP / 256));
            REP_END() }
            END_PHASE(1);
            if (IN_PHASE()) { REP_BEGIN(2)
                scan::Params sp{XBCPL, ZPL, DT, s_alog + j * 32, s_d + j * 32, SSQP, dry};
                for (int u = vcu; u < NB * 32; u += G) scan::unit(sp, u >> 5, u & 31, (LAS char*)lds);
            REP_END() }
            END_PHASE(2);
            if (IN_PHASE()) { REP_BEGIN(4)
                pg8::Gemm g{ZPL, (const bf16*)((const char*)Wb + W_SSD_OUT + j * W_SSD_OUT_SZ), SSD_DI, SSD_DI, 256, 0};
                pg8::StaticOrder S; S.init(M / 256, D / 256, G, bx);
                epi::EpiResidualG E{xsrc, xout, XB, SSQ, SSQP, dry};
                pg8::gemm_phase(lds, lds + EPI_OFF, g, S, E);
            REP_END() }
            END_PHASE(4);
        } else {
            if (IN_PHASE()) { REP_BEGIN(5)
                pg8::Gemm g{XB, (const bf16*)((const char*)Wb + W_AT_IN + j * W_AT_IN_SZ), D, D, 256, 0};
                pg8::StaticOrder S; S.init(M / 256, AT_IN / 256, G, bx);
                epi::EpiQKV E{BIG, SSQ, a_qg + j * 64, a_kg + j * 64, ROPE};
                pg8::gemm_phase(lds, lds + EPI_OFF, g, S, E);
            REP_END() }
            END_PHASE(5);
            if (IN_PHASE()) { REP_BEGIN(6)
                attn::Params ap{BIG, cst[j], cst[2 + j], dry};
                for (int pi = vcu; pi < 512; pi += G) {
                    const int bh = pi >> 3, s = pi & 7;
                    attn::unit(ap, bh >> 3, bh & 7, s, (LAS char*)lds);
                    attn::unit(ap, bh >> 3, bh & 7, 15 - s, (LAS char*)lds);
                }
            REP_END() }
            END_PHASE(6);
            if (IN_PHASE()) { REP_BEGIN(7)
                pg8::Gemm g{BIG, (const bf16*)((const char*)Wb + W_AT_OUT + j * W_AT_OUT_SZ), AT_IN, D, 256, 0};
                pg8::StaticOrder S; S.init(M / 256, D / 256, G, bx);
                epi::EpiResidual E{xsrc, xout, XB, SSQ, dry};
                pg8::gemm_phase(lds, lds + EPI_OFF, g, S, E);
            REP_END() }
            END_PHASE(7);
        }
        if (IN_PHASE()) { REP_BEGIN(8)
            pg8::Gemm g{XB, (const bf16*)((const char*)Wb + W_UP + layer * W_UP_SZ), D, D, 254, -2};
            pg8::StaticOrder S; S.init(65, 2 * DFF / 256, G, bx);
            epi::EpiConvGate E{BIG, SSQ, f_cw + (size_t)layer * 3 * 2 * DFF, f_cb + (size_t)layer * 2 * DFF, dry * PROBE_EPI_MODE};
            pg8::gemm_phase(lds, lds + EPI_OFF, g, S, E);
            if (layer < 3) RUN_FILL(layer == 0 ? 1 : (layer == 1 ? 2 : 4), 65 * (2 * DFF / 256));
        REP_END() }
        END_PHASE(8);
        if (IN_PHASE()) { REP_BEGIN(9)
            pg8::Gemm g{BIG, (const bf16*)((const char*)Wb + W_DOWN + layer * W_DOWN_SZ), DFF, DFF, 256, 0};
            pg8::StaticOrder S; S.init(M / 256, D / 256, G, bx);
            epi::EpiResidual E{xout, xout, XB, SSQ, dry};
            pg8::gemm_phase(lds, lds + EPI_OFF, g, S, E);
        REP_END() }
        END_PHASE(9);
    }
#ifdef PROBE_EXTRA_BARS
    for (int i_ = 0; i_ < PROBE_EXTRA_BARS; ++i_) GRID_BAR();
#endif
}
#undef CONV_MATRIX
#undef RUN_FILL
#undef x_in
#undef pos
#undef nmg
#undef nfg
#undef s_inw
#undef s_cw
#undef s_cb
#undef s_dtb
#undef s_alog
#undef s_d
#undef s_ng
#undef s_ow
#undef a_inw
#undef a_qg
#undef a_kg
#undef a_lq1
#undef a_lk1
#undef a_lq2
#undef a_lk2
#undef a_sg
#undef a_ow
#undef f_uw
#undef f_cw
#undef f_cb
#undef f_dw
#undef xout
#undef ws
#undef cst
#undef SSQ
#undef ROPE
#undef DT
#undef SSQP
#undef Wb
#undef XB
#undef BIG
#undef CPT
#undef ZPL
#undef XBCPL
#undef ARGP
constexpr int N_PHASES = 1 + 2 * 5 + 2 * 5;

static int g_grid = 0;
static void launch(void* const* d_in, float* d_out, void* d_ws, int ph_lo, int ph_hi, hipStream_t stream) {
    if (g_grid == 0) {
        int dev = 0, cus = 0;
        if (hipGetDevice(&dev) != hipSuccess || hipDeviceGetAttribute(&cus, hipDeviceAttributeMultiprocessorCount, dev) != hipSuccess) { fprintf(stderr, "device query failed\n"); g_grid = -1; return; }
        if (hipFuncSetAttribute((const void*)mega_fwd, hipFuncAttributeMaxDynamicSharedMemorySize, LDS_BYTES) != hipSuccess) { fprintf(stderr, "hipFuncSetAttribute failed\n"); g_grid = -1; return; }
        int per_cu = 0;
        (void)hipOccupancyMaxActiveBlocksPerMultiprocessor(&per_cu, (const void*)mega_fwd, NWAVES * 64, LDS_BYTES);
        (void)hipGetLastError();
        g_grid = cus;
        fprintf(stderr, "mega_fwd: %d CUs, occupancy query %d per CU\n", cus, per_cu);
    }
    if (g_grid < 0) return;
    (void)hipMemsetAsync((char*)d_ws + WS_CTL, 0, CTL_ZERO_BYTES, stream);
    Args a{};
    for (int i = 0; i < 25; ++i) a.in[i] = d_in[i];
    a.out = d_out; a.ws = (unsigned char*)d_ws; a.ph_lo = ph_lo; a.ph_hi = ph_hi;
    void* params[] = {&a};
    hipError_t e = hipLaunchCooperativeKernel((const void*)mega_fwd, dim3(g_grid), dim3(NWAVES * 64), params, LDS_BYTES, stream);
    if (e != hipSuccess) fprintf(stderr, "cooperative launch failed: %s (grid %d)\n", hipGetErrorString(e), g_grid);
}
}
extern "C" void kernel_launch(void* const* d_in, const int* in_sizes, int n_in, void* d_out, int out_size, void* d_ws, size_t ws_size, hipStream_t stream) {
    (void)in_sizes; (void)n_in; (void)out_size; (void)ws_size;
    mk::launch(d_in, (float*)d_out, d_ws, 0, mk::N_PHASES, stream);
}
```

Before: 2.729 ms.

## Store residual stream as bf16 hi/lo pair and split weight-transpose fill work

The fp32 residual stream is replaced by two bf16 buffers (high part plus remainder) that are read and written in the residual epilogues, with fp32 kept only for the first layer's input and the final output. This is meant to cut residual read/write bytes while keeping near-fp32 precision. The change also switches the epilogues to the PERM layout, splits the idle-CU weight transpose fill into parts run before and after the GEMM, and derives lane ids from mbcnt instead of threadIdx. It adds an extra workspace buffer and some precision risk from the hi/lo reconstruction.

```diff
diff --git a/kernel.hip b/kernel.hip
--- a/kernel.hip
+++ b/kernel.hip
@@ -2,6 +2,8 @@
 #include <stdint.h>
 #include <math.h>
 #include <cstdio>
+__device__ __forceinline__ int hw_lane_() { unsigned m = ~0u; asm volatile("" : "+s"(m)); return (int)__builtin_amdgcn_mbcnt_hi(m, __builtin_amdgcn_mbcnt_lo(m, 0u)); }
+#define HW_LANE() hw_lane_()
 namespace pg8 {
 #define PG8_LAS __attribute__((address_space(3)))
 typedef unsigned short bf16_t;
@@ -32,12 +34,12 @@
 __device__ __forceinline__ unsigned cvt_pk_bf16(float lo, float hi) { unsigned r; asm volatile("v_cvt_pk_bf16_f32 %0, %1, %2" : "=v"(r) : "v"(lo), "v"(hi)); return r; }
 
 template <class Epi, class Sched>
-__device__ __forceinline__ void gemm_phase(PG8_LAS unsigned char* lds, PG8_LAS unsigned char* elds, const Gemm g, const Sched& S, const Epi& E) {
-    int tid = threadIdx.x; asm volatile("" : "+v"(tid));
+__device__ __forceinline__ void gemm_phase(PG8_LAS unsigned char* lds, PG8_LAS unsigned char* elds, const Gemm g, const Sched& S, const Epi& E, const int wave_s) {
+    int tid = wave_s * 64 + HW_LANE(); asm volatile("" : "+v"(tid));
     const int wid = __builtin_amdgcn_readfirstlane(tid >> 6), lane = tid & 63, wr = wid >> 2, wc = wid & 3, fr = lane & 15, fq = lane >> 4;
     const int K = g.K, nt = K / BK, lda = g.lda;
     unsigned voffA[2], voffB[2]; int aoff, boff;
-#define PG8_LANECONST() do { int t_ = threadIdx.x; asm volatile("" : "+v"(t_)); const int fr_ = t_ & 15, fq_ = (t_ >> 4) & 3; \
+#define PG8_LANECONST() do { int t_ = wave_s * 64 + HW_LANE(); asm volatile("" : "+v"(t_)); const int fr_ = t_ & 15, fq_ = (t_ >> 4) & 3; \
         _Pragma("unroll") for (int i = 0; i < 2; ++i) { int R, C; stage_rc(t_ * 16 + i * 8192, R, C); const int Rb = Epi::PERM ? ((R & ~31) + perm32(R & 31)) : R; \
             const int Ra = Epi::ROWIL ? ((R & ~63) | ((R & 15) << 2) | ((R >> 4) & 3)) : R;     \
             voffA[i] = (unsigned)(Ra * lda + C) * 2u; voffB[i] = (unsigned)(Rb * K + C) * 2u; } \
@@ -61,8 +63,8 @@
 #define PG8_SCHED __builtin_amdgcn_sched_barrier(0)
     Unit cur, nxt; int ui = 0;
     if (!S.next(0, cur)) return;
-    if constexpr (Epi::KGROUP) E.unit_begin(cur, elds);
-    float zf = 0.f; asm volatile("" : "+v"(zf));
+    if constexpr (Epi::KGROUP) E.unit_begin(cur, elds, wave_s);
+    float zf = 0.f; if constexpr (!Epi::KGROUP) asm volatile("" : "+v"(zf));
     f32x4 acc[2][2][4][2];
 #pragma unroll
     for (int a = 0; a < 2; ++a)
@@ -109,7 +111,7 @@
 #pragma unroll
                     for (int n = 0; n < 2; ++n) acc[a][b][m][n] = (f32x4){zf, zf, zf, zf};
         cur = nxt; cA = nA; cB = nB; ++ui;
-        if constexpr (Epi::KGROUP) E.unit_begin(cur, elds);
+        if constexpr (Epi::KGROUP) E.unit_begin(cur, elds, wave_s);
         PG8_LANECONST();
         if (wr == 1) PG8_BAR;
     }
@@ -166,38 +168,55 @@
 }
 __device__ __forceinline__ float silu_fast(float v) { return v * __builtin_amdgcn_rcpf(1.0f + __builtin_amdgcn_exp2f(-1.4426950408889634f * v)); }
 
-struct EpiResidual {
-    static constexpr bool PERM = false, ROWIL = false, KGROUP = false;
-    const float* xin; float* xout; bf16_t* xb; float* ssq; int dry;
+template <int MODE  > struct EpiResidual {
+    static constexpr bool PERM = true, ROWIL = false, KGROUP = false;
+    const float* xin_f32; float* xout_f32; bf16_t* xh; bf16_t* xl; float* ssq; int dry;
     __device__ __forceinline__ void operator()(f32x4 (&acc)[2][2][4][2], const Unit& u, int wr, int wc, EPI_LAS unsigned char* elds) const {
-        int fr, fq; { int t_ = threadIdx.x; asm volatile("" : "+v"(t_)); fr = t_ & 15; fq = (t_ >> 4) & 3; }
+        int fr, fq; { int t_ = HW_LANE(); asm volatile("" : "+v"(t_)); fr = t_ & 15; fq = (t_ >> 4) & 3; }
         EPI_LAS float* P = (EPI_LAS float*)elds;
-        const int col0 = u.pn * 256 + wc * 32 + 4 * fq;
+        const int col0 = u.pn * 256 + wc * 32 + 8 * fq;
 #pragma unroll
         for (int ai = 0; ai < 2; ++ai) {
-            f32x4 xv[4][2][2];
+            u32x4 xa[4][2], xb_[4][2];
 #pragma unroll
             for (int m = 0; m < 4; ++m)
 #pragma unroll
-                for (int bj = 0; bj < 2; ++bj)
-#pragma unroll
-                    for (int n = 0; n < 2; ++n) xv[m][bj][n] = *(const f32x4*)(xin + (size_t)(u.pm * 256 + ai * 128 + wr * 64 + m * 16 + fr) * DMODEL + col0 + bj * 128 + n * 16);
+                for (int bj = 0; bj < 2; ++bj) {
+                    const size_t o = (size_t)(u.pm * 256 + ai * 128 + wr * 64 + m * 16 + fr) * DMODEL + col0 + bj * 128;
+                    if (MODE == 1) { xa[m][bj] = *(const u32x4*)(xin_f32 + o); xb_[m][bj] = *(const u32x4*)(xin_f32 + o + 4); }
+                    else { xa[m][bj] = *(const u32x4*)(xh + o); xb_[m][bj] = *(const u32x4*)(xl + o); }
+                }
 #pragma unroll
             for (int m = 0; m < 4; ++m) {
                 const int row = u.pm * 256 + ai * 128 + wr * 64 + m * 16 + fr;
-                const size_t off = (size_t)row * DMODEL + col0;
                 float s = 0.f;
 #pragma unroll
-                for (int bj = 0; bj < 2; ++bj)
-#pragma unroll
-                    for (int n = 0; n < 2; ++n) {
-                        const size_t o = off + bj * 128 + n * 16;
-                        const f32x4 v = xv[m][bj][n] + acc[ai][bj][m][n];
-                        if (!dry) *(f32x4*)(xout + o) = v;
-                        u32x2 w; w.x = cvt_pk_bf16(v[0], v[1]); w.y = cvt_pk_bf16(v[2], v[3]);
-                        *(u32x2*)(xb + o) = w;
-                        s += (v[0] * v[0] + v[1] * v[1]) + (v[2] * v[2] + v[3] * v[3]);
+                for (int bj = 0; bj < 2; ++bj) {
+                    const size_t o = (size_t)row * DMODEL + col0 + bj * 128;
+                    f32x4 v0, v1;
+                    if (MODE == 1) { v0 = __builtin_bit_cast(f32x4, xa[m][bj]); v1 = __builtin_bit_cast(f32x4, xb_[m][bj]); }
+                    else {
+#pragma unroll
+                        for (int i = 0; i < 2; ++i) {
+                            v0[2 * i] = __builtin_bit_cast(float, xa[m][bj][i] << 16) + __builtin_bit_cast(float, xb_[m][bj][i] << 16);
+                            v0[2 * i + 1] = __builtin_bit_cast(float, xa[m][bj][i] & 0xffff0000u) + __builtin_bit_cast(float, xb_[m][bj][i] & 0xffff0000u);
+                            v1[2 * i] = __builtin_bit_cast(float, xa[m][bj][2 + i] << 16) + __builtin_bit_cast(float, xb_[m][bj][2 + i] << 16);
+                            v1[2 * i + 1] = __builtin_bit_cast(float, xa[m][bj][2 + i] & 0xffff0000u) + __builtin_bit_cast(float, xb_[m][bj][2 + i] & 0xffff0000u);
+                        }
                     }
+                    v0 = v0 + acc[ai][bj][m][0]; v1 = v1 + acc[ai][bj][m][1];
+                    s += ((v0[0] * v0[0] + v0[1] * v0[1]) + (v0[2] * v0[2] + v0[3] * v0[3])) + ((v1[0] * v1[0] + v1[1] * v1[1]) + (v1[2] * v1[2] + v1[3] * v1[3]));
+                    if (MODE == 2) { if (!dry) { *(f32x4*)(xout_f32 + o) = v0; *(f32x4*)(xout_f32 + o + 4) = v1; } }
+                    else {
+                        u32x4 h; h.x = cvt_pk_bf16(v0[0], v0[1]); h.y = cvt_pk_bf16(v0[2], v0[3]); h.z = cvt_pk_bf16(v1[0], v1[1]); h.w = cvt_pk_bf16(v1[2], v1[3]);
+                        u32x4 l;
+                        l.x = cvt_pk_bf16(v0[0] - __builtin_bit_cast(float, h.x << 16), v0[1] - __builtin_bit_cast(float, h.x & 0xffff0000u));
+                        l.y = cvt_pk_bf16(v0[2] - __builtin_bit_cast(float, h.y << 16), v0[3] - __builtin_bit_cast(float, h.y & 0xffff0000u));
+                        l.z = cvt_pk_bf16(v1[0] - __builtin_bit_cast(float, h.z << 16), v1[1] - __builtin_bit_cast(float, h.z & 0xffff0000u));
+                        l.w = cvt_pk_bf16(v1[2] - __builtin_bit_cast(float, h.w << 16), v1[3] - __builtin_bit_cast(float, h.w & 0xffff0000u));
+                        if (!dry) { *(u32x4*)(xh + o) = h; *(u32x4*)(xl + o) = l; }
+                    }
+                }
                 s += __shfl_xor(s, 16); s += __shfl_xor(s, 32);
                 if (fq == 0) P[(ai * 128 + wr * 64 + m * 16 + fr) * 4 + wc] = s;
             }
@@ -209,11 +228,11 @@
     }
 };
 
-struct EpiResidualG {
-    static constexpr bool PERM = false, ROWIL = false, KGROUP = true;
-    const float* xin; float* xout; bf16_t* xb; float* ssq; const float* ssqp; int dry;
-    __device__ __forceinline__ void unit_begin(const Unit& u, EPI_LAS unsigned char* elds) const {
-        int t = threadIdx.x; asm volatile("" : "+v"(t));
+template <int MODE> struct EpiResidualG {
+    static constexpr bool PERM = true, ROWIL = false, KGROUP = true;
+    const float* xin_f32; bf16_t* xh; bf16_t* xl; float* ssq; const float* ssqp; int dry;
+    __device__ __forceinline__ void unit_begin(const Unit& u, EPI_LAS unsigned char* elds, int wave_s) const {
+        int t = wave_s * 64 + HW_LANE(); asm volatile("" : "+v"(t));
         if (t < 256) {
             const f32x4* p = (const f32x4*)(ssqp + (size_t)(u.pm * 256 + t) * 32);
             float r[4];
@@ -223,7 +242,7 @@
         }
     }
     __device__ __forceinline__ void kgroup(f32x4 (&acc)[2][2][4][2], int g, int wr, EPI_LAS unsigned char* elds) const {
-        int fr; { int t_ = threadIdx.x; asm volatile("" : "+v"(t_)); fr = t_ & 15; }
+        int fr; { int t_ = HW_LANE(); asm volatile("" : "+v"(t_)); fr = t_ & 15; }
         const EPI_LAS float* RG = (const EPI_LAS float*)(elds + 4096) + (g - 1);
 #pragma unroll
         for (int ai = 0; ai < 2; ++ai)
@@ -236,7 +255,7 @@
     }
     __device__ __forceinline__ void operator()(f32x4 (&acc)[2][2][4][2], const Unit& u, int wr, int wc, EPI_LAS unsigned char* elds) const {
         kgroup(acc, 4, wr, elds);
-        const EpiResidual R{xin, xout, xb, ssq, dry};
+        const EpiResidual<MODE> R{xin_f32, nullptr, xh, xl, ssq, dry};
         R(acc, u, wr, wc, elds);
     }
 };
@@ -245,7 +264,7 @@
     static constexpr bool PERM = true, ROWIL = false, KGROUP = false;
     bf16_t* proj; float* dt; const float* dtbias; const float* ssq;
     __device__ __forceinline__ void operator()(f32x4 (&acc)[2][2][4][2], const Unit& u, int wr, int wc, EPI_LAS unsigned char*) const {
-        int fr, fq; { int t_ = threadIdx.x; asm volatile("" : "+v"(t_)); fr = t_ & 15; fq = (t_ >> 4) & 3; }
+        int fr, fq; { int t_ = HW_LANE(); asm volatile("" : "+v"(t_)); fr = t_ & 15; fq = (t_ >> 4) & 3; }
         float rsv[2][4]; rstd8<16>(ssq, u.pm * 256 + wr * 64 + fr, false, rsv);
 #pragma unroll
         for (int ai = 0; ai < 2; ++ai)
@@ -279,7 +298,7 @@
     static constexpr bool PERM = true, ROWIL = false, KGROUP = false;
     bf16_t* proj; const float* ssq; const float* qg; const float* kg; const float* rope;
     __device__ __forceinline__ void operator()(f32x4 (&acc)[2][2][4][2], const Unit& u, int wr, int wc, EPI_LAS unsigned char* elds) const {
-        int fr, fq; { int t_ = threadIdx.x; asm volatile("" : "+v"(t_)); fr = t_ & 15; fq = (t_ >> 4) & 3; }
+        int fr, fq; { int t_ = HW_LANE(); asm volatile("" : "+v"(t_)); fr = t_ & 15; fq = (t_ >> 4) & 3; }
         EPI_LAS float* P = (EPI_LAS float*)elds;
         EPI_LAS f32x4* RT = (EPI_LAS f32x4*)(elds + 8192);
         const bool isqk = u.pn < 8;
@@ -407,7 +426,7 @@
         }
     }
     __device__ __forceinline__ void operator()(f32x4 (&acc)[2][2][4][2], const Unit& u, int wr, int wc, EPI_LAS unsigned char* elds) const {
-        int fr, fq; { int t_ = threadIdx.x; asm volatile("" : "+v"(t_)); fr = t_ & 15; fq = (t_ >> 4) & 3; }
+        int fr, fq; { int t_ = HW_LANE(); asm volatile("" : "+v"(t_)); fr = t_ & 15; fq = (t_ >> 4) & 3; }
         const int R0 = u.pm * 253 - 3;
         EPI_LAS f32x4* hb = (EPI_LAS f32x4*)elds;
         const int t_id = (wr * 4 + wc) * 64 + fq * 16 + fr;
@@ -494,9 +513,10 @@
                     const f32x4 uv = bu + w0u * xu2 + w1u * xu1 + w2u * cu;
                     const f32x4 o = silu4(gv) * uv;
                     if (n == 0) { keep[ai][m].x = cvt_pk_bf16(o[0], o[1]); keep[ai][m].y = cvt_pk_bf16(o[2], o[3]); }
-                    else if (trow >= 2 && row < MROWS && !dry) {
+                    else if (trow >= 2 && row < MROWS) {
                         u32x4 w; w.x = keep[ai][m].x; w.y = keep[ai][m].y; w.z = cvt_pk_bf16(o[0], o[1]); w.w = cvt_pk_bf16(o[2], o[3]);
-                        *(u32x4*)(H + (size_t)row * DFF + ch - 4) = w;
+                        asm volatile("" :: "v"(w.x), "v"(w.y), "v"(w.z), "v"(w.w));
+                        if (!dry) *(u32x4*)(H + (size_t)row * DFF + ch - 4) = w;
                     }
                 }
                 asm volatile("" ::: "memory");
@@ -504,7 +524,7 @@
         }
     }
     __device__ __forceinline__ void operator()(f32x4 (&acc)[2][2][4][2], const Unit& u, int wr, int wc, EPI_LAS unsigned char* elds) const {
-        int fr, fq; { int t_ = threadIdx.x; asm volatile("" : "+v"(t_)); fr = t_ & 15; fq = (t_ >> 4) & 3; }
+        int fr, fq; { int t_ = HW_LANE(); asm volatile("" : "+v"(t_)); fr = t_ & 15; fq = (t_ >> 4) & 3; }
         const int R0 = u.pm * 254 - 2;
         EPI_LAS f32x4* hb = (EPI_LAS f32x4*)elds;
         const int t_id = (wr * 4 + wc) * 64 + fq * 16 + fr;
@@ -551,8 +571,8 @@
 
 struct Params { bf16_t* qkv; float mb; float lam; int dry; };
 
-__device__ __forceinline__ void unit(const Params& P, int b, int h, int blk, AT_LAS char* lds) {
-    int tid = threadIdx.x; asm volatile("" : "+v"(tid));
+__device__ __forceinline__ void unit(const Params& P, int b, int h, int blk, AT_LAS char* lds, const int wave_s) {
+    int tid = wave_s * 64 + HW_LANE(); asm volatile("" : "+v"(tid));
     const int lane = tid & 63, r32 = lane & 31, hi = lane >> 5;
     const int wid = __builtin_amdgcn_readfirstlane(tid >> 6), comp = wid >> 2, w4 = wid & 3;
     const size_t rowb = (size_t)b * SEQ;
@@ -706,8 +726,8 @@
 
 struct Params { const bf16_t* xbc; bf16_t* zp; const float* dt; const float* a_log; const float* dskip; float* ssqp; int dry; };
 
-__device__ __forceinline__ void unit(const Params& P, int b, int h, SC_LAS char* lds) {
-    int tid = threadIdx.x; asm volatile("" : "+v"(tid));
+__device__ __forceinline__ void unit(const Params& P, int b, int h, SC_LAS char* lds, const int wave_s) {
+    int tid = wave_s * 64 + HW_LANE(); asm volatile("" : "+v"(tid));
     const int wid = __builtin_amdgcn_readfirstlane(tid >> 6);
     const int g = h >> 3;
     const size_t rowb = (size_t)b * SEQ;
@@ -912,7 +932,7 @@
 constexpr size_t WS_BIG = ((WS_XB + XB_BYTES + MiB - 1) / MiB) * MiB;
 constexpr size_t BIG_BYTES = (size_t)M * SSD_LD * 2;
 constexpr size_t WS_DBG = WS_BIG + BIG_BYTES;
-constexpr size_t WS_END = WS_DBG;
+constexpr size_t WS_END = WS_DBG + (size_t)M * D * 2;
 static_assert(WS_END <= 352 * MiB, "workspace map exceeds the guaranteed 352 MiB");
 constexpr int CW_BAR = 1024;
 constexpr int RING_BYTES = 131072, EPI_OFF = RING_BYTES, EPI_BYTES = 26624, MISC_OFF = EPI_OFF + EPI_BYTES;
@@ -937,9 +957,9 @@
 #define XB_SPIN(cond, bar) do { unsigned _sp = 0; while (cond) { __builtin_amdgcn_s_sleep(1); \
     if ((++_sp & 255u) == 0u) { if (xb_ld(&(bar)[XB_TMO])) break; if (_sp > XB_SPIN_CAP) { atomicAdd(&(bar)[XB_TMO], 1u); break; } } } } while (0)
 struct XcdBarrier { unsigned* bar; unsigned x; volatile LAS unsigned* st; };
-__device__ __forceinline__ XcdBarrier xcd_barrier_post(unsigned* bar, volatile LAS unsigned* st) {
+__device__ __forceinline__ XcdBarrier xcd_barrier_post(unsigned* bar, volatile LAS unsigned* st, bool leader) {
     XcdBarrier b; b.bar = bar; b.x = xb_xcc_id(); b.st = st;
-    if (threadIdx.x == 0) (void)xb_add(&bar[XB_XCNT(b.x)], 1u);
+    if (leader) (void)xb_add(&bar[XB_XCNT(b.x)], 1u);
     return b;
 }
 __device__ __forceinline__ void xcd_barrier_complete(unsigned* bar, unsigned x, unsigned& nloc, unsigned& nx) {
@@ -955,10 +975,10 @@
     }
     nloc = mine > 0u ? mine : 1u; nx = cnt > 0u ? cnt : 1u;
 }
-__device__ __forceinline__ void xcd_barrier(const XcdBarrier& b) {
+__device__ __forceinline__ void xcd_barrier(const XcdBarrier& b, const int wave_s) {
     asm volatile("s_waitcnt vmcnt(0)" ::: "memory");
     __syncthreads();
-    if (threadIdx.x == 0) {
+    if (wave_s == 0 && HW_LANE() == 0) {
         unsigned* bar = b.bar; asm volatile("" : "+s"(bar));
         __builtin_amdgcn_s_waitcnt(0);
         unsigned nloc = b.st[0], nx = b.st[1];
@@ -1031,12 +1051,13 @@
     volatile LAS unsigned* MISC = (volatile LAS unsigned*)(lds + MISC_OFF);
     const int G = gridDim.x; const int bx = blockIdx.x; const int vcu = (G % 8 == 0) ? (bx % 8) * (G / 8) + bx / 8 : bx;
     gu32* ctl = (gu32*)(args.ws + WS_CTL);
-    if (threadIdx.x < 64) MISC[threadIdx.x] = 0u;
+    const int wave_s = __builtin_amdgcn_readfirstlane((int)threadIdx.x >> 6);
+    if (wave_s == 0) MISC[HW_LANE()] = 0u;
     __syncthreads();
-    XcdBarrier bar = xcd_barrier_post((unsigned*)ctl + CW_BAR, MISC + 8);
-#define GRID_BAR() xcd_barrier(bar)
+    XcdBarrier bar = xcd_barrier_post((unsigned*)ctl + CW_BAR, MISC + 8, wave_s == 0 && HW_LANE() == 0);
+#define GRID_BAR() xcd_barrier(bar, wave_s)
     LAS unsigned long long* AP = (LAS unsigned long long*)(lds + MISC_OFF + 256);
-    if (threadIdx.x < 27) AP[threadIdx.x] = ((const unsigned long long*)&args)[threadIdx.x];
+    if (wave_s == 0 && HW_LANE() < 27) AP[HW_LANE()] = ((const unsigned long long*)&args)[HW_LANE()];
     __syncthreads();
 #define ARGP(T, i) ((T)(GAS void*)ldarg(AP, i))
 #define x_in   ARGP(const float*, 0)
@@ -1074,11 +1095,12 @@
 #define Wb     ((bf16*)(ws + WS_W))
 #define XB     ((bf16*)(ws + WS_XB + XB_PAD_FRONT))
 #define BIG    ((bf16*)(ws + WS_BIG))
+#define XLO    ((bf16*)(ws + WS_DBG))
 #define CPT    ((float*)(ws + WS_CP))
 #define ZPL    ((bf16*)(ws + WS_BIG))
 #define XBCPL  ((bf16*)(ws + WS_BIG + (size_t)M * SSD_DI * 2))
 #define CONV_MATRIX(kind_, idx_, worker_, nworkers_) do { \
-        int tid_ = threadIdx.x; asm volatile("" : "+v"(tid_)); const int lane_ = tid_ & 63, wave_ = __builtin_amdgcn_readfirstlane(tid_ >> 6); \
+        int tid_ = wave_s * 64 + HW_LANE(); asm volatile("" : "+v"(tid_)); const int lane_ = tid_ & 63, wave_ = wave_s; \
         LAS float* scr_ = (LAS float*)(lds + wave_ * 16384); const int j_ = (idx_); \
         constexpr int I_SI = (D / 64) * (SSD_IN / 32), I_SO = (SSD_DI / 64) * (D / 32), I_AI = (D / 64) * (AT_IN / 32), I_AO = (D / 64) * (D / 32), I_UP = (D / 64) * (2 * DFF / 32), I_DN = (DFF / 64) * (D / 32); \
         if ((kind_) == 0) { for (int it = (worker_); it < I_SI; it += 2 * (nworkers_)) transpose_item(s_inw + (size_t)j_ * D * SSD_IN, D, SSD_IN, nmg + (2 * j_) * D, 1023, 1.0f, (bf16*)((char*)Wb + W_SSD_IN + j_ * W_SSD_IN_SZ), RowId(), scr_, it, (it + (nworkers_) < I_SI) ? it + (nworkers_) : -1, lane_); \
@@ -1091,10 +1113,11 @@
         else if ((kind_) == 4) { for (int it = (worker_); it < I_UP; it += 2 * (nworkers_)) transpose_item(f_uw + (size_t)j_ * D * 2 * DFF, D, 2 * DFF, nfg + j_ * D, 1023, 1.0f, (bf16*)((char*)Wb + W_UP + j_ * W_UP_SZ), RowUp(), scr_, it, (it + (nworkers_) < I_UP) ? it + (nworkers_) : -1, lane_); } \
         else { for (int it = (worker_); it < I_DN; it += 2 * (nworkers_)) transpose_item(f_dw + (size_t)j_ * DFF * D, DFF, D, nullptr, 0, 1.0f, (bf16*)((char*)Wb + W_DOWN + j_ * W_DOWN_SZ), RowId(), scr_, it, (it + (nworkers_) < I_DN) ? it + (nworkers_) : -1, lane_); } \
     } while (0)
-#define RUN_FILL(fid_, nwg_) do { const int idle0_ = (nwg_) % G; if (bx >= idle0_ && idle0_ > 0) { \
-        const int wk_ = (bx - idle0_) * NWAVES + __builtin_amdgcn_readfirstlane((int)threadIdx.x >> 6), nwk_ = (G - idle0_) * NWAVES; \
+#define RUN_FILL(fid_, nwg_, part_) do { const int idle0_ = (nwg_) % G; if (bx >= idle0_ && idle0_ > 0) { \
+        const int wk_ = (bx - idle0_) * NWAVES + wave_s, nwk_ = (G - idle0_) * NWAVES; \
           \
-        unsigned long long code_ = (fid_) == 0 ? 0xff3020504010ull : (fid_) == 1 ? 0xff5141ull : (fid_) == 2 ? 0xff1101ull : (fid_) == 3 ? 0xff31215242ull : 0xff5343ull; \
+        unsigned long long code_ = (part_) == 0 ? ((fid_) == 0 ? 0xff1040ull : (fid_) == 1 ? 0xff51ull : (fid_) == 2 ? 0xff11ull : (fid_) == 3 ? 0xff42ull : 0xff53ull) \
+                                                : ((fid_) == 0 ? 0xff302050ull : (fid_) == 1 ? 0xff41ull : (fid_) == 2 ? 0xff01ull : (fid_) == 3 ? 0xff312152ull : 0xff43ull); \
         for (;;) { const int e_ = (int)(code_ & 0xffu); if (e_ == 0xff) break; code_ >>= 8; CONV_MATRIX(e_ >> 4, e_ & 15, wk_, nwk_); } } } while (0)
     const int lo = args.ph_lo, hi = args.ph_hi;
     int phase = 0;
@@ -1112,8 +1135,8 @@
 #endif
 
     if (IN_PHASE()) { REP_BEGIN(0)
-        int tid = threadIdx.x; asm volatile("" : "+v"(tid));
-        const int lane = tid & 63, wave = __builtin_amdgcn_readfirstlane(tid >> 6);
+        int tid = wave_s * 64 + HW_LANE(); asm volatile("" : "+v"(tid));
+        const int lane = tid & 63, wave = wave_s;
         LAS float* scr = (LAS float*)(lds + wave * 16384);
         const int gw = vcu * NWAVES + wave, NGW = G * NWAVES;
         CONV_MATRIX(0, 0, gw, NGW);
@@ -1151,26 +1174,26 @@
 
     for (int layer = 0; layer < 4; ++layer) {
         const int j = layer >> 1;
-        const float* xsrc = (layer == 0) ? x_in : xout;
         if ((layer & 1) == 0) {
             if (IN_PHASE()) { REP_BEGIN(1)
                 pg8::Gemm g{XB, (const bf16*)((const char*)Wb + W_SSD_IN + j * W_SSD_IN_SZ), D, D, 253, -3};
                 pg8::StaticOrder S; S.init(65, SSD_NP / 256, G, bx);
                 epi::EpiSsdConv E{ZPL, XBCPL, DT, SSQ, CPT + (size_t)j * 5 * SSD_NP};
-                pg8::gemm_phase(lds, lds + EPI_OFF, g, S, E);
-                RUN_FILL(layer == 0 ? 0 : 3, 65 * (SSD_NP / 256));
+                RUN_FILL(layer == 0 ? 0 : 3, 65 * (SSD_NP / 256), 0); __syncthreads();
+                pg8::gemm_phase(lds, lds + EPI_OFF, g, S, E, wave_s);
+                RUN_FILL(layer == 0 ? 0 : 3, 65 * (SSD_NP / 256), 1);
             REP_END() }
             END_PHASE(1);
             if (IN_PHASE()) { REP_BEGIN(2)
                 scan::Params sp{XBCPL, ZPL, DT, s_alog + j * 32, s_d + j * 32, SSQP, dry};
-                for (int u = vcu; u < NB * 32; u += G) scan::unit(sp, u >> 5, u & 31, (LAS char*)lds);
+                for (int u = vcu; u < NB * 32; u += G) scan::unit(sp, u >> 5, u & 31, (LAS char*)lds, wave_s);
             REP_END() }
             END_PHASE(2);
             if (IN_PHASE()) { REP_BEGIN(4)
                 pg8::Gemm g{ZPL, (const bf16*)((const char*)Wb + W_SSD_OUT + j * W_SSD_OUT_SZ), SSD_DI, SSD_DI, 256, 0};
                 pg8::StaticOrder S; S.init(M / 256, D / 256, G, bx);
-                epi::EpiResidualG E{xsrc, xout, XB, SSQ, SSQP, dry};
-                pg8::gemm_phase(lds, lds + EPI_OFF, g, S, E);
+                if (layer == 0) { epi::EpiResidualG<1> E{x_in, XB, XLO, SSQ, SSQP, dry}; pg8::gemm_phase(lds, lds + EPI_OFF, g, S, E, wave_s); }
+                else { epi::EpiResidualG<0> E{nullptr, XB, XLO, SSQ, SSQP, dry}; pg8::gemm_phase(lds, lds + EPI_OFF, g, S, E, wave_s); }
             REP_END() }
             END_PHASE(4);
         } else {
@@ -1178,23 +1201,23 @@
                 pg8::Gemm g{XB, (const bf16*)((const char*)Wb + W_AT_IN + j * W_AT_IN_SZ), D, D, 256, 0};
                 pg8::StaticOrder S; S.init(M / 256, AT_IN / 256, G, bx);
                 epi::EpiQKV E{BIG, SSQ, a_qg + j * 64, a_kg + j * 64, ROPE};
-                pg8::gemm_phase(lds, lds + EPI_OFF, g, S, E);
+                pg8::gemm_phase(lds, lds + EPI_OFF, g, S, E, wave_s);
             REP_END() }
             END_PHASE(5);
             if (IN_PHASE()) { REP_BEGIN(6)
                 attn::Params ap{BIG, cst[j], cst[2 + j], dry};
                 for (int pi = vcu; pi < 512; pi += G) {
                     const int bh = pi >> 3, s = pi & 7;
-                    attn::unit(ap, bh >> 3, bh & 7, s, (LAS char*)lds);
-                    attn::unit(ap, bh >> 3, bh & 7, 15 - s, (LAS char*)lds);
+                    attn::unit(ap, bh >> 3, bh & 7, s, (LAS char*)lds, wave_s);
+                    attn::unit(ap, bh >> 3, bh & 7, 15 - s, (LAS char*)lds, wave_s);
                 }
             REP_END() }
             END_PHASE(6);
             if (IN_PHASE()) { REP_BEGIN(7)
                 pg8::Gemm g{BIG, (const bf16*)((const char*)Wb + W_AT_OUT + j * W_AT_OUT_SZ), AT_IN, D, 256, 0};
                 pg8::StaticOrder S; S.init(M / 256, D / 256, G, bx);
-                epi::EpiResidual E{xsrc, xout, XB, SSQ, dry};
-                pg8::gemm_phase(lds, lds + EPI_OFF, g, S, E);
+                epi::EpiResidual<0> E{nullptr, nullptr, XB, XLO, SSQ, dry};
+                pg8::gemm_phase(lds, lds + EPI_OFF, g, S, E, wave_s);
             REP_END() }
             END_PHASE(7);
         }
@@ -1202,15 +1225,16 @@
             pg8::Gemm g{XB, (const bf16*)((const char*)Wb + W_UP + layer * W_UP_SZ), D, D, 254, -2};
             pg8::StaticOrder S; S.init(65, 2 * DFF / 256, G, bx);
             epi::EpiConvGate E{BIG, SSQ, f_cw + (size_t)layer * 3 * 2 * DFF, f_cb + (size_t)layer * 2 * DFF, dry * PROBE_EPI_MODE};
-            pg8::gemm_phase(lds, lds + EPI_OFF, g, S, E);
-            if (layer < 3) RUN_FILL(layer == 0 ? 1 : (layer == 1 ? 2 : 4), 65 * (2 * DFF / 256));
+            if (layer < 3) { RUN_FILL(layer == 0 ? 1 : (layer == 1 ? 2 : 4), 65 * (2 * DFF / 256), 0); __syncthreads(); }
+            pg8::gemm_phase(lds, lds + EPI_OFF, g, S, E, wave_s);
+            if (layer < 3) RUN_FILL(layer == 0 ? 1 : (layer == 1 ? 2 : 4), 65 * (2 * DFF / 256), 1);
         REP_END() }
         END_PHASE(8);
         if (IN_PHASE()) { REP_BEGIN(9)
             pg8::Gemm g{BIG, (const bf16*)((const char*)Wb + W_DOWN + layer * W_DOWN_SZ), DFF, DFF, 256, 0};
             pg8::StaticOrder S; S.init(M / 256, D / 256, G, bx);
-            epi::EpiResidual E{xout, xout, XB, SSQ, dry};
-            pg8::gemm_phase(lds, lds + EPI_OFF, g, S, E);
+            if (layer == 3) { epi::EpiResidual<2> E{nullptr, xout, XB, XLO, SSQ, dry}; pg8::gemm_phase(lds, lds + EPI_OFF, g, S, E, wave_s); }
+            else { epi::EpiResidual<0> E{nullptr, nullptr, XB, XLO, SSQ, dry}; pg8::gemm_phase(lds, lds + EPI_OFF, g, S, E, wave_s); }
         REP_END() }
         END_PHASE(9);
     }
@@ -1255,6 +1279,7 @@
 #undef Wb
 #undef XB
 #undef BIG
+#undef XLO
 #undef CPT
 #undef ZPL
 #undef XBCPL
```

Result: faster. 2.664 ms (-2.4%).
